# Kernel optimization log

Hardware: AMD Instinct MI355X
Metric: run time of the kernel (lower is better)

Reference implementation:

```python
"""Hybrid decoder trunk: DEPTH layers, each a single gated mixer sub-layer.

Inputs: x (BATCH, SEQ, D_MODEL) f32, c (BATCH, D_MODEL) f32 per-sequence conditioning,
positions (BATCH, SEQ) int32 absolute positions (per-sequence offset + arange).
Each layer: adaLN (shift, scale, gate from c) around pre-RMSNorm; ONE combined input
projection whose columns are partitioned among three parallel causal mixers:
  A) HGRN2 gated linear recurrence with state expansion (chunkwise),
  B) DSA-style sparse attention: lightweight relu indexer -> per-query top-k -> gathered MQA
     softmax attention with QK-norm and rotary,
  C) S5-style complex-diagonal MIMO state-space layer (associative scan) + GLU.
Each branch output is multiplied by its own SiLU gate path, projected to D_MODEL, merged by
per-channel sigmoid gates (one per branch, computed from the normalised input), then one
output projection and adaLN-gated residual add. Output: (BATCH, SEQ, D_MODEL).
"""
import math
import jax, jax.numpy as jnp
from jax import lax

D_MODEL = 1024
BATCH = 8
SEQ = 2048
DEPTH = 4

BRANCH_WIDTH = 512
N_BRANCH = 3
EPS = 1e-6
NEG_BIG = -1e30
HG_HEADS = 4
HG_DIM = 128
HG_CHUNK = 64
AT_HEADS = 4
AT_DIM = 128
IDX_HEADS = 8
IDX_DIM = 64
TOPK_MAX = 256
Q_BLOCK = 128
ROPE_THETA = 10000.0
S5_GROUP = 16
S5_GROUPS = BRANCH_WIDTH // S5_GROUP
S5_STATE = 64

IN_SPLITS = (
    HG_HEADS * HG_DIM, HG_HEADS * HG_DIM, HG_HEADS * HG_DIM, BRANCH_WIDTH,
    AT_HEADS * AT_DIM, AT_DIM, AT_DIM, BRANCH_WIDTH,
    IDX_HEADS * IDX_DIM, IDX_DIM, IDX_HEADS,
    BRANCH_WIDTH, BRANCH_WIDTH,
    N_BRANCH * D_MODEL,
)
N_IN = 4 * BRANCH_WIDTH + (2 * BRANCH_WIDTH + 2 * AT_DIM) + (IDX_HEADS * IDX_DIM + IDX_DIM + IDX_HEADS) + 2 * BRANCH_WIDTH + N_BRANCH * D_MODEL


def rms_norm(x, g):
    x32 = x.astype(jnp.float32)
    r = lax.rsqrt(jnp.mean(x32 * x32, axis=-1, keepdims=True) + EPS)
    return (x32 * r).astype(x.dtype) * g


def rope_tables(positions, dim):
    inv_freq = ROPE_THETA ** (-jnp.arange(0, dim, 2, dtype=jnp.float32) / dim)
    ang = positions.astype(jnp.float32)[..., None] * inv_freq
    return jnp.cos(ang)[:, :, None, :], jnp.sin(ang)[:, :, None, :]


def apply_rope(x, cos, sin):
    half = x.shape[-1] // 2
    x1 = x[..., :half].astype(jnp.float32)
    x2 = x[..., half:].astype(jnp.float32)
    out = jnp.concatenate([x1 * cos - x2 * sin, x2 * cos + x1 * sin], axis=-1)
    return out.astype(x.dtype)


def split_cols(p):
    out = []
    o = 0
    for n in IN_SPLITS:
        out.append(p[..., o:o + n])
        o += n
    return out


def hgrn2_mixer(q, fz, i, lb, onorm_g):
    """q, fz, i: (B,S,H*d); lb: (H*d,) lower bound. Returns (B,S,H*d)."""
    B, S, W = q.shape
    C = HG_CHUNK
    NC = S // C
    lb = lb.astype(jnp.float32)
    sg = jax.nn.sigmoid(fz.astype(jnp.float32))
    f = lb + (1.0 - lb) * sg
    log_f = jnp.log(jnp.maximum(f, 1e-30))
    k = 1.0 - f

    def to_chunks(a):
        return a.astype(jnp.float32).reshape(B, NC, C, HG_HEADS, HG_DIM).transpose(1, 0, 3, 2, 4)

    tri = jnp.tril(jnp.ones((C, C), dtype=bool))[None, None, :, :, None]

    def step(state, inp):
        qc, kc, vc, lfc = inp
        b = jnp.cumsum(lfc, axis=2)
        o_inter = jnp.einsum('bhtd,bhde->bhte', qc * jnp.exp(b), state)
        diff = b[:, :, :, None, :] - b[:, :, None, :, :]
        decay = jnp.where(tri, jnp.exp(jnp.where(tri, diff, 0.0)), 0.0)
        scores = jnp.einsum('bhtd,bhsd,bhtsd->bhts', qc, kc, decay)
        o_intra = jnp.einsum('bhts,bhse->bhte', scores, vc)
        b_last = b[:, :, -1:, :]
        k_dec = kc * jnp.exp(b_last - b)
        state = jnp.exp(b_last[:, :, 0, :])[..., None] * state + jnp.einsum('bhsd,bhse->bhde', k_dec, vc)
        return state, o_inter + o_intra

    state0 = jnp.zeros((B, HG_HEADS, HG_DIM, HG_DIM), jnp.float32)
    _, o = lax.scan(step, state0, (to_chunks(q), to_chunks(k), to_chunks(i), to_chunks(log_f)))
    o = o.transpose(1, 0, 3, 2, 4).reshape(B, S, HG_HEADS, HG_DIM).astype(q.dtype)
    o = rms_norm(o, onorm_g)
    return o.reshape(B, S, W)


def dsa_mixer(q, k, v, iq, ik, iw, positions, qn_g, kn_g):
    """q: (B,S,H*dh), k/v: (B,S,dh) shared head, iq: (B,S,HI*di), ik: (B,S,di), iw: (B,S,HI)."""
    B, S, _ = q.shape
    topk = min(TOPK_MAX, S // 4)
    NB = S // Q_BLOCK
    cos, sin = rope_tables(positions, AT_DIM)
    cos_i, sin_i = rope_tables(positions, IDX_DIM)
    q = apply_rope(rms_norm(q.reshape(B, S, AT_HEADS, AT_DIM), qn_g), cos, sin)
    k = apply_rope(rms_norm(k[:, :, None, :], kn_g), cos, sin)[:, :, 0, :]
    iq = apply_rope(iq.reshape(B, S, IDX_HEADS, IDX_DIM), cos_i, sin_i)
    ik = apply_rope(ik[:, :, None, :], cos_i, sin_i)[:, :, 0, :]
    scale = 1.0 / math.sqrt(AT_DIM)
    key_pos = jnp.arange(S)

    def blocks(a):
        return jnp.moveaxis(a.reshape((B, NB, Q_BLOCK) + a.shape[2:]), 1, 0)

    def one_block(args):
        qb, iqb, iwb, blk = args
        qpos = blk * Q_BLOCK + jnp.arange(Q_BLOCK)
        rel = jax.nn.relu(jnp.einsum('bqhd,bsd->bqhs', iqb, ik).astype(jnp.float32))
        isc = jnp.einsum('bqhs,bqh->bqs', rel, iwb.astype(jnp.float32))
        causal = key_pos[None, :] <= qpos[:, None]
        isc = jnp.where(causal[None], isc, NEG_BIG)
        _, idx = lax.top_k(isc, topk)
        ksel = jax.vmap(lambda kk, ii: kk[ii])(k, idx)
        vsel = jax.vmap(lambda vv, ii: vv[ii])(v, idx)
        logits = jnp.einsum('bqhd,bqkd->bqhk', qb, ksel).astype(jnp.float32) * scale
        valid = idx <= qpos[None, :, None]
        logits = jnp.where(valid[:, :, None, :], logits, NEG_BIG)
        p = jax.nn.softmax(logits, axis=-1).astype(v.dtype)
        return jnp.einsum('bqhk,bqkd->bqhd', p, vsel)

    out = lax.map(one_block, (blocks(q), blocks(iq), blocks(iw), jnp.arange(NB)))
    return jnp.moveaxis(out, 0, 1).reshape(B, S, AT_HEADS * AT_DIM)


def s5_mixer(u, a_re, a_im, log_dt, b_re, b_im, c_re, c_im, d_skip, glu_w, glu_b):
    """u: (B,S,W) with W = G*16 channels; one 64-dim complex diagonal state per group."""
    B, S, W = u.shape
    f32 = jnp.float32
    ug = u.astype(f32).reshape(B, S, S5_GROUPS, S5_GROUP)
    a_re = a_re.astype(f32); a_im = a_im.astype(f32)
    dt = jnp.exp(log_dt.astype(f32))[:, None]
    mag = jnp.exp(a_re * dt)
    ang = a_im * dt
    abar_re = mag * jnp.cos(ang)
    abar_im = mag * jnp.sin(ang)
    nr = abar_re - 1.0
    ni = abar_im
    den = a_re * a_re + a_im * a_im
    fr = (nr * a_re + ni * a_im) / den
    fi = (ni * a_re - nr * a_im) / den
    b_re = b_re.astype(f32); b_im = b_im.astype(f32)
    bbar_re = fr[..., None] * b_re - fi[..., None] * b_im
    bbar_im = fr[..., None] * b_im + fi[..., None] * b_re
    bu_re = jnp.einsum('bsgc,gpc->bsgp', ug, bbar_re)
    bu_im = jnp.einsum('bsgc,gpc->bsgp', ug, bbar_im)
    ar_t = jnp.broadcast_to(abar_re, bu_re.shape)
    ai_t = jnp.broadcast_to(abar_im, bu_re.shape)

    def combine(e1, e2):
        a1r, a1i, b1r, b1i = e1
        a2r, a2i, b2r, b2i = e2
        return (a2r * a1r - a2i * a1i,
                a2r * a1i + a2i * a1r,
                a2r * b1r - a2i * b1i + b2r,
                a2r * b1i + a2i * b1r + b2i)

    _, _, xr, xi = lax.associative_scan(combine, (ar_t, ai_t, bu_re, bu_im), axis=1)
    y = (jnp.einsum('gcp,bsgp->bsgc', c_re.astype(f32), xr)
         - jnp.einsum('gcp,bsgp->bsgc', c_im.astype(f32), xi))
    y = y.reshape(B, S, W) + d_skip.astype(f32) * u.astype(f32)
    y = jax.nn.gelu(y).astype(u.dtype)
    return y * jax.nn.sigmoid(y @ glu_w + glu_b)


def hybrid_layer(x, c, lb, ada_w, ada_b, norm_g, w_in, hg_onorm_g, at_qnorm_g, at_knorm_g,
                 s5_a_re, s5_a_im, s5_log_dt, s5_b_re, s5_b_im, s5_c_re, s5_c_im, s5_d,
                 s5_glu_w, s5_glu_b, w_branch, w_out, positions):
    B, S, D = x.shape
    mod = jax.nn.silu(c) @ ada_w + ada_b
    shift, scale, gate = jnp.split(mod[:, None, :], 3, axis=-1)
    h = rms_norm(x, norm_g) * (1.0 + scale) + shift
    proj = h @ w_in
    (hg_q, hg_f, hg_i, hg_g, at_q, at_k, at_v, at_g,
     ix_q, ix_k, ix_w, s5_u, s5_g, merge_g) = split_cols(proj)
    ya = hgrn2_mixer(hg_q, hg_f, hg_i, lb, hg_onorm_g) * jax.nn.silu(hg_g)
    yb = dsa_mixer(at_q, at_k, at_v, ix_q, ix_k, ix_w, positions, at_qnorm_g, at_knorm_g) * jax.nn.silu(at_g)
    yc = s5_mixer(s5_u, s5_a_re, s5_a_im, s5_log_dt, s5_b_re, s5_b_im, s5_c_re, s5_c_im,
                  s5_d, s5_glu_w, s5_glu_b) * jax.nn.silu(s5_g)
    ys = jnp.stack([ya, yb, yc], axis=2)
    yd = jnp.einsum('bsnw,nwd->bsnd', ys, w_branch)
    gates = jax.nn.sigmoid(merge_g).reshape(B, S, N_BRANCH, D)
    merged = jnp.einsum('bsnd,bsnd->bsd', gates, yd)
    return x + gate * (merged @ w_out)


def setup_inputs(seed: int = 0) -> dict:
    key = jax.random.key(seed)
    ks = jax.random.split(key, 26)
    f32 = jnp.float32
    L, D, W, G, P = DEPTH, D_MODEL, BRANCH_WIDTH, S5_GROUPS, S5_STATE
    nrm = lambda k, shape, s: jax.random.normal(k, shape, f32) * s
    x = nrm(ks[0], (BATCH, SEQ, D), 1.0)
    c = nrm(ks[1], (BATCH, D), 1.0)
    offsets = jax.random.randint(ks[2], (BATCH, 1), 0, 1024, dtype=jnp.int32)
    positions = (offsets + jnp.arange(SEQ, dtype=jnp.int32)[None, :]).astype(jnp.int32)
    n_idx = jnp.arange(P, dtype=f32)
    return {
        "x": x,
        "c": c,
        "positions": positions,
        "ada_w": nrm(ks[3], (L, D, 3 * D), 0.5 * D ** -0.5),
        "ada_b": nrm(ks[4], (L, 3 * D), 0.02),
        "norm_g": 1.0 + nrm(ks[5], (L, D), 0.01),
        "w_in": nrm(ks[6], (L, D, N_IN), D ** -0.5),
        "hg_lb_logits": nrm(ks[7], (L, HG_HEADS * HG_DIM), 0.1),
        "hg_onorm_g": 1.0 + nrm(ks[8], (L, HG_DIM), 0.01),
        "at_qnorm_g": 1.0 + nrm(ks[9], (L, AT_DIM), 0.01),
        "at_knorm_g": 1.0 + nrm(ks[10], (L, AT_DIM), 0.01),
        "s5_a_re": -0.5 + nrm(ks[11], (L, G, P), 0.01),
        "s5_a_im": math.pi * n_idx[None, None, :] + nrm(ks[12], (L, G, P), 0.01),
        "s5_log_dt": jax.random.uniform(ks[13], (L, G), f32, math.log(1e-3), math.log(1e-1)),
        "s5_b_re": nrm(ks[14], (L, G, P, S5_GROUP), (2.0 * S5_GROUP) ** -0.5),
        "s5_b_im": nrm(ks[15], (L, G, P, S5_GROUP), (2.0 * S5_GROUP) ** -0.5),
        "s5_c_re": nrm(ks[16], (L, G, S5_GROUP, P), (2.0 * P) ** -0.5),
        "s5_c_im": nrm(ks[17], (L, G, S5_GROUP, P), (2.0 * P) ** -0.5),
        "s5_d": nrm(ks[18], (L, W), 1.0),
        "s5_glu_w": nrm(ks[19], (L, W, W), W ** -0.5),
        "s5_glu_b": nrm(ks[20], (L, W), 0.02),
        "w_branch": nrm(ks[21], (L, N_BRANCH, W, D), W ** -0.5),
        "w_out": nrm(ks[22], (L, D, D), D ** -0.5),
    }


def reference(x, c, positions, ada_w, ada_b, norm_g, w_in, hg_lb_logits, hg_onorm_g,
              at_qnorm_g, at_knorm_g, s5_a_re, s5_a_im, s5_log_dt, s5_b_re, s5_b_im,
              s5_c_re, s5_c_im, s5_d, s5_glu_w, s5_glu_b, w_branch, w_out):
    p = jax.nn.softmax(hg_lb_logits.astype(jnp.float32), axis=0)
    lb_all = jnp.cumsum(p, axis=0) - p[0:1]
    for l in range(DEPTH):
        x = hybrid_layer(x, c, lb_all[l], ada_w[l], ada_b[l], norm_g[l], w_in[l], hg_onorm_g[l],
                         at_qnorm_g[l], at_knorm_g[l], s5_a_re[l], s5_a_im[l], s5_log_dt[l],
                         s5_b_re[l], s5_b_im[l], s5_c_re[l], s5_c_im[l], s5_d[l],
                         s5_glu_w[l], s5_glu_b[l], w_branch[l], w_out[l], positions)
    return x
```

## Files before the change

### kernel.hip

```cpp
#include <hip/hip_runtime.h>
#include <hip/hip_cooperative_groups.h>
#include <hip/hip_fp16.h>
#include <cstdio>
namespace cg = cooperative_groups;

constexpr int D = 1024, NB = 8, S = 2048, T = NB * S, NL = 4, W = 512, NIN = 8008, NPK = 8192;
constexpr int C_S5U = 3912, C_MG = 4936;
constexpr float EPS = 1e-6f;
constexpr int LDS_BYTES = 135168;
#define LAS __attribute__((address_space(3)))
typedef _Float16 h8 __attribute__((ext_vector_type(8)));
typedef _Float16 h2 __attribute__((ext_vector_type(2)));
typedef float f32x4 __attribute__((ext_vector_type(4)));
typedef unsigned u32x4 __attribute__((ext_vector_type(4)));

struct Params {
    const float *x, *c; const int* pos;
    const float *ada_w, *ada_b, *norm_g, *w_in, *lb_logits, *onorm_g, *qn_g, *kn_g;
    const float *a_re, *a_im, *log_dt, *b_re, *b_im, *c_re, *c_im, *s5_d, *glu_w, *glu_b, *w_branch, *w_out;
    float* out;
    float *mod, *lb, *abar, *bbar, *ropeA, *ropeI;
    __half *win16, *wb16, *wo16, *wglu16;
    __half *h16, *q16, *v16, *hgg16, *atq16, *atk16, *atv16, *atg16, *ixq16, *ixk16, *s5u16, *s5g16, *mg16, *ys, *ypre16, *merged16;
    float *lf32, *ixw32, *mp32; unsigned* dbg; unsigned* mask; unsigned* xbar; __half *kf16, *vf16, *ikf16; __half* stT16; float* dec32; float *pw, *sg, *e32; __half *kmat16, *hs16, *gs16, *x16;
};

__device__ __forceinline__ float sigmoid_f(float v) { return 1.f / (1.f + expf(-v)); }
__device__ __forceinline__ float silu_f(float v) { return v / (1.f + expf(-v)); }
__device__ __forceinline__ float gelu_tanh_f(float v) { return 0.5f * v * (1.f + tanhf(0.7978845608028654f * (v + 0.044715f * v * v * v))); }
__device__ __forceinline__ float wave_sum(float v) {
#pragma unroll
    for (int o = 32; o > 0; o >>= 1) v += __shfl_xor(v, o);
    return v;
}
__device__ __forceinline__ void lds_fence() { asm volatile("s_waitcnt lgkmcnt(0)" ::: "memory"); }
__device__ __forceinline__ int tidx() { int t = threadIdx.x; asm volatile("" : "+v"(t)); return t; }

__device__ void phase0(const Params& p) {
    const size_t gtid = (size_t)blockIdx.x * blockDim.x + tidx(), nth = (size_t)gridDim.x * blockDim.x;
    {
        for (size_t i = gtid; i < (size_t)NL * 3072 * 8; i += nth) {
            const int col = (int)(i % 3072), ksl = (int)((i / 3072) % 8), l = (int)(i / (3072 * 8));
            const float* w = p.ada_w + ((size_t)l * 1024 + ksl * 128) * 3072 + col;
            float acc[NB];
#pragma unroll
            for (int b = 0; b < NB; ++b) acc[b] = ksl == 0 ? p.ada_b[l * 3072 + col] : 0.f;
#pragma unroll 4
            for (int k = 0; k < 128; ++k) {
                const float wv = w[(size_t)k * 3072];
#pragma unroll
                for (int b = 0; b < NB; ++b) { const float cv = p.c[b * 1024 + ksl * 128 + k]; acc[b] += (cv / (1.f + __expf(-cv))) * wv; }
            }
#pragma unroll
            for (int b = 0; b < NB; ++b) atomicAdd(p.mod + ((size_t)l * NB + b) * 3072 + col, acc[b]);
        }
    }
    for (size_t i = gtid; i < 512; i += nth) {
        float lg[NL], mx = -1e30f;
#pragma unroll
        for (int l = 0; l < NL; ++l) { lg[l] = p.lb_logits[l * 512 + i]; mx = fmaxf(mx, lg[l]); }
        float s = 0.f;
#pragma unroll
        for (int l = 0; l < NL; ++l) { lg[l] = expf(lg[l] - mx); s += lg[l]; }
        float cum = 0.f;
#pragma unroll
        for (int l = 0; l < NL; ++l) { const float pr = lg[l] / s; cum += pr; p.lb[l * 512 + i] = cum - lg[0] / s; }
    }
    for (size_t i = gtid; i < (size_t)NL * 32 * 64; i += nth) {
        const int lg = (int)(i / 64);
        const double dt = exp((double)p.log_dt[lg]);
        const double are = p.a_re[i], aim = p.a_im[i];
        const double mag = exp(are * dt), ang = aim * dt;
        const double abr = mag * cos(ang), abi = mag * sin(ang);
        const double nr = abr - 1.0, ni = abi, den = are * are + aim * aim;
        const double fr = (nr * are + ni * aim) / den, fi = (ni * are - nr * aim) / den;
        p.abar[i * 2] = (float)abr; p.abar[i * 2 + 1] = (float)abi;
        for (int c = 0; c < 16; ++c) {
            const double br = p.b_re[i * 16 + c], bi = p.b_im[i * 16 + c];
            p.bbar[(i * 16 + c) * 2] = (float)(fr * br - fi * bi);
            p.bbar[(i * 16 + c) * 2 + 1] = (float)(fr * bi + fi * br);
        }
    }
    for (size_t i = gtid; i < (size_t)T * 64; i += nth) {
        const int t = (int)(i / 64), j = (int)(i % 64);
        const double inv = pow(10000.0, -(double)(2 * j) / 128.0);
        const double ang = (double)p.pos[t] * inv;
        p.ropeA[i * 2] = (float)cos(ang); p.ropeA[i * 2 + 1] = (float)sin(ang);
    }
    for (size_t i = gtid; i < (size_t)T * 32; i += nth) {
        const int t = (int)(i / 32), j = (int)(i % 32);
        const double inv = pow(10000.0, -(double)(2 * j) / 64.0);
        const double ang = (double)p.pos[t] * inv;
        p.ropeI[i * 2] = (float)cos(ang); p.ropeI[i * 2 + 1] = (float)sin(ang);
    }
}

__device__ __forceinline__ unsigned pk2(float a, float b) { h2 v = {(_Float16)a, (_Float16)b}; return __builtin_bit_cast(unsigned, v); }
__device__ void phase_h(const Params& p, int l) {
    const float* xin = l == 0 ? p.x : p.out;
    const int w = tidx() >> 6, lane = tidx() & 63;
    for (int row = blockIdx.x * 8 + w; row < T; row += gridDim.x * 8) {
        const int b = row / S;
        const float* xr = xin + (size_t)row * D;
        float4 v[4]; float ss = 0.f;
#pragma unroll
        for (int i = 0; i < 4; ++i) { v[i] = *(const float4*)(xr + i * 256 + lane * 4); ss += v[i].x * v[i].x + v[i].y * v[i].y + v[i].z * v[i].z + v[i].w * v[i].w; }
        ss = wave_sum(ss);
        const float r = rsqrtf(ss * (1.f / D) + EPS);
        const float* md = p.mod + ((size_t)l * NB + b) * 3072;
#pragma unroll
        for (int i = 0; i < 4; ++i) {
            const int k = i * 256 + lane * 4;
            const float4 g = *(const float4*)(p.norm_g + l * D + k), sh = *(const float4*)(md + k), sc = *(const float4*)(md + D + k);
            uint2 o;
            o.x = pk2(v[i].x * r * g.x * (1.f + sc.x) + sh.x, v[i].y * r * g.y * (1.f + sc.y) + sh.y);
            o.y = pk2(v[i].z * r * g.z * (1.f + sc.z) + sh.z, v[i].w * r * g.w * (1.f + sc.w) + sh.w);
            *(uint2*)(p.h16 + (size_t)row * D + k) = o;
        }
    }
}
template <class CM>
__device__ void conv_transpose(const float* __restrict__ src, int ldsrc, int K, __half* __restrict__ dst, int N, CM colmap, float* lds, int part, int nparts) {
    float (*ts)[65] = (float (*)[65])lds;
    const int tid = tidx(), nkt = K / 64, nnt = N / 64;
    for (int tile = part; tile < nkt * nnt; tile += nparts) {
        const int kt = tile % nkt, nt = tile / nkt, k0 = kt * 64, n0 = nt * 64;
        __syncthreads();
#pragma unroll
        for (int i = 0; i < 8; ++i) {
            const int idx = tid + 512 * i, k = idx >> 6, n = idx & 63;
            const int sc = colmap(n0 + n);
            ts[k][n] = sc >= 0 ? src[(size_t)(k0 + k) * ldsrc + sc] : 0.f;
        }
        __syncthreads();
        const int n = tid >> 3, k8 = (tid & 7) * 8;
        u32x4 w;
        { h2 a = {(_Float16)ts[k8 + 0][n], (_Float16)ts[k8 + 1][n]}; w.x = __builtin_bit_cast(unsigned, a); }
        { h2 a = {(_Float16)ts[k8 + 2][n], (_Float16)ts[k8 + 3][n]}; w.y = __builtin_bit_cast(unsigned, a); }
        { h2 a = {(_Float16)ts[k8 + 4][n], (_Float16)ts[k8 + 5][n]}; w.z = __builtin_bit_cast(unsigned, a); }
        { h2 a = {(_Float16)ts[k8 + 6][n], (_Float16)ts[k8 + 7][n]}; w.w = __builtin_bit_cast(unsigned, a); }
        *(u32x4*)(dst + (size_t)(n0 + n) * K + k0 + k8) = w;
    }
}
struct CmIdent { __device__ int operator()(int n) const { return n; } };
struct CmWin { __device__ int operator()(int n) const { return n < C_S5U ? n : (n < 4096 ? -1 : n - 184); } };

__device__ void conv_layer(const Params& p, int l, float* lds) {
    conv_transpose(p.w_in + (size_t)l * D * NIN, NIN, D, p.win16, NPK, CmWin(), lds, blockIdx.x, gridDim.x);
    for (int n = 0; n < 3; ++n)
        conv_transpose(p.w_branch + ((size_t)l * 3 + n) * W * D, D, W, p.wb16 + (size_t)n * D * W, D, CmIdent(), lds, blockIdx.x, gridDim.x);
    conv_transpose(p.w_out + (size_t)l * D * D, D, D, p.wo16, D, CmIdent(), lds, blockIdx.x, gridDim.x);
    conv_transpose(p.glu_w + (size_t)l * W * W, W, W, p.wglu16, W, CmIdent(), lds, blockIdx.x, gridDim.x);
    __syncthreads();
}
namespace pg {
constexpr int BM = 256, BK = 64, HALF = 128, HTB = HALF * BK * 2, STAGE_BYTES = 8 * HTB, NXCD = 8, WGM = 8;
__device__ __forceinline__ int lds_byte(int r, int c) { const int st = (r >> 4) * 2 + (c >> 5), rr = r & 15, cc = c & 31, ob = rr * 64 + cc * 2; return st * 1024 + (ob ^ (((ob >> 9) & 1) << 5)); }
__device__ __forceinline__ void stage_rc(int b, int& R, int& C) { const int st = b / 1024, sb = b % 1024, swz = sb ^ (((sb >> 9) & 1) << 5); R = (st >> 1) * 16 + swz / 64; C = (st & 1) * 32 + (swz % 64) / 2; }
__device__ __forceinline__ int perm32(int rho) { const int n = rho >> 4, i = rho & 15; return 8 * (i >> 2) + 4 * n + (i & 3); }
struct Unit { int pm, pn, aux; const char* A; const char* B; };
__device__ __forceinline__ void tile_of(int L, int nM, int nN, int& pm, int& pn) {
    const int nwg = nM * nN; int wgid = L;
    { const int q = nwg / NXCD, r = nwg % NXCD, xcd = wgid % NXCD, off = wgid / NXCD; wgid = (xcd < r ? xcd * (q + 1) : r * (q + 1) + (xcd - r) * q) + off; }
    const int nig = WGM * nN, gid = wgid / nig, fm = gid * WGM, gsz = (nM - fm) < WGM ? (nM - fm) : WGM;
    pm = fm + ((wgid % nig) % gsz); pn = (wgid % nig) / gsz;
}
template <class Epi, class Sched>
__device__ __forceinline__ void gemm_phase(LAS unsigned char* lds, const int K, const Sched& S, const Epi& E) {
    int tid = tidx();
    const int wid = __builtin_amdgcn_readfirstlane(tid >> 6), lane = tid & 63, wr = wid >> 2, wc = wid & 3, fr = lane & 15, fq = lane >> 4;
    const int nt = K / BK;
    unsigned voffA[2], voffB[2];
#pragma unroll
    for (int i = 0; i < 2; ++i) { int R, C; stage_rc(tid * 16 + i * 8192, R, C); const int Rb = Epi::PERM ? ((R & ~31) + perm32(R & 31)) : R;
        voffA[i] = (unsigned)(R * K + C) * 2u; voffB[i] = (unsigned)(Rb * K + C) * 2u; }
    const size_t kstep = (size_t)(BK * 2);
    const size_t hstep = (size_t)HALF * K * 2;
    const unsigned ldsw = (unsigned)wid * 1024u;
    const int aoff = lds_byte(wr * 64 + fr, fq * 8), boff = lds_byte(wc * 32 + fr, fq * 8);
#define PG_SA(b, h) (((b) * 2 + (h)) * HTB)
#define PG_SB(b, h) ((4 + (b) * 2 + (h)) * HTB)
#define PG_STAGE(bufoff, gbase, voff) do { _Pragma("unroll") for (int _i = 0; _i < 2; ++_i) \
        __builtin_amdgcn_global_load_lds((const unsigned*)((const char*)(gbase) + (voff)[_i]), (LAS unsigned*)(lds + (bufoff) + ldsw + _i * 8192), 16, 0, 0); } while (0)
#define PG_LDA(dst, b, h) do { _Pragma("unroll") for (int m = 0; m < 4; ++m) _Pragma("unroll") for (int k = 0; k < 2; ++k) dst[m][k] = *(const LAS h8*)(lds + PG_SA(b, h) + aoff + m * 2048 + k * 1024); } while (0)
#define PG_LDB(dst, b, h) do { _Pragma("unroll") for (int n = 0; n < 2; ++n) _Pragma("unroll") for (int k = 0; k < 2; ++k) dst[n][k] = *(const LAS h8*)(lds + PG_SB(b, h) + boff + n * 2048 + k * 1024); } while (0)
#define PG_MMA(ai, bj, At, Bt) do { __builtin_amdgcn_s_setprio(1); _Pragma("unroll") for (int m = 0; m < 4; ++m) _Pragma("unroll") for (int n = 0; n < 2; ++n) _Pragma("unroll") for (int k = 0; k < 2; ++k) \
        acc[ai][bj][m][n] = __builtin_amdgcn_mfma_f32_16x16x32_f16(Bt[n][k], At[m][k], acc[ai][bj][m][n], 0, 0, 0); __builtin_amdgcn_s_setprio(0); } while (0)
#define PG_WAIT_V(n) asm volatile("s_waitcnt vmcnt(" #n ")" ::: "memory")
#define PG_WAIT_L(n) asm volatile("s_waitcnt lgkmcnt(" #n ")" ::: "memory")
#define PG_BAR __builtin_amdgcn_s_barrier()
#define PG_SCHED __builtin_amdgcn_sched_barrier(0)
    Unit cur, nxt; int ui = 0;
    if (!S.next(0, cur)) return;
    f32x4 acc[2][2][4][2];
#pragma unroll
    for (int a = 0; a < 2; ++a)
#pragma unroll
        for (int b = 0; b < 2; ++b)
#pragma unroll
            for (int m = 0; m < 4; ++m)
#pragma unroll
                for (int n = 0; n < 2; ++n) acc[a][b][m][n] = (f32x4){0.f, 0.f, 0.f, 0.f};
    h8 At[4][2], B0[2][2], B1[2][2];
    const char* cA = cur.A; const char* cB = cur.B;
    PG_STAGE(PG_SB(0, 0), cB, voffB); PG_STAGE(PG_SA(0, 0), cA, voffA); PG_STAGE(PG_SB(0, 1), cB + hstep, voffB); PG_STAGE(PG_SA(0, 1), cA + hstep, voffA);
    if (wr == 1) PG_BAR;
    PG_WAIT_V(4); PG_BAR;
    PG_STAGE(PG_SB(1, 0), cB + kstep, voffB); PG_STAGE(PG_SA(1, 0), cA + kstep, voffA); PG_STAGE(PG_SB(1, 1), cB + hstep + kstep, voffB);
    PG_WAIT_V(6); PG_BAR;
    for (;;) {
        const bool has_next = S.next(ui + 1, nxt);
        const char* nA = has_next ? nxt.A : cA; const char* nB = has_next ? nxt.B : cB;
        for (int t = 0; t < nt; t += 2) {
            const bool last = (t == nt - 2);
            const char* a1 = cA + (size_t)(t + 1) * kstep;
            const char* a2 = last ? nA : cA + (size_t)(t + 2) * kstep; const char* b2 = last ? nB : cB + (size_t)(t + 2) * kstep;
            const char* a3 = a2 + kstep; const char* b3 = b2 + kstep;
            PG_LDB(B0, 0, 0); PG_SCHED; PG_LDA(At, 0, 0); PG_STAGE(PG_SA(1, 1), a1 + hstep, voffA);
            PG_WAIT_L(8); PG_BAR; PG_WAIT_L(0); PG_MMA(0, 0, At, B0); PG_BAR; PG_SCHED;
            PG_LDB(B1, 0, 1); PG_STAGE(PG_SB(0, 0), b2, voffB);
            PG_BAR; PG_WAIT_L(0); PG_MMA(0, 1, At, B1); PG_BAR;
            PG_LDA(At, 0, 1); PG_STAGE(PG_SA(0, 0), a2, voffA);
            PG_BAR; PG_WAIT_L(0); PG_MMA(1, 0, At, B0); PG_BAR; PG_SCHED;
            PG_STAGE(PG_SB(0, 1), b2 + hstep, voffB);
            PG_WAIT_V(6); PG_BAR; PG_MMA(1, 1, At, B1); PG_BAR;
            PG_LDB(B0, 1, 0); PG_SCHED; PG_LDA(At, 1, 0); PG_STAGE(PG_SA(0, 1), a2 + hstep, voffA);
            PG_WAIT_L(8); PG_BAR; PG_WAIT_L(0); PG_MMA(0, 0, At, B0); PG_BAR; PG_SCHED;
            PG_LDB(B1, 1, 1); PG_STAGE(PG_SB(1, 0), b3, voffB);
            PG_BAR; PG_WAIT_L(0); PG_MMA(0, 1, At, B1); PG_BAR;
            PG_LDA(At, 1, 1); PG_STAGE(PG_SA(1, 0), a3, voffA);
            PG_BAR; PG_WAIT_L(0); PG_MMA(1, 0, At, B0); PG_BAR; PG_SCHED;
            PG_STAGE(PG_SB(1, 1), b3 + hstep, voffB);
            PG_WAIT_V(6); PG_BAR; PG_MMA(1, 1, At, B1); PG_BAR;
        }
        E(acc, cur, wr, wc, fr, fq);
        if (!has_next) break;
        if constexpr (!Epi::KEEP_ACC) {
#pragma unroll
        for (int a = 0; a < 2; ++a)
#pragma unroll
            for (int b = 0; b < 2; ++b)
#pragma unroll
                for (int m = 0; m < 4; ++m)
#pragma unroll
                    for (int n = 0; n < 2; ++n) acc[a][b][m][n] = (f32x4){0.f, 0.f, 0.f, 0.f};
        }
        cur = nxt; cA = nA; cB = nB; ++ui;
    }
    PG_WAIT_V(0);
    if (wr == 0) PG_BAR;
    PG_BAR;
#undef PG_SA
#undef PG_SB
#undef PG_STAGE
#undef PG_LDA
#undef PG_LDB
#undef PG_MMA
#undef PG_WAIT_V
#undef PG_WAIT_L
#undef PG_BAR
#undef PG_SCHED
}
}
__device__ __forceinline__ float fsig(float v) { return 1.f / (1.f + __expf(-v)); }
__device__ __forceinline__ float fsilu(float v) { return v / (1.f + __expf(-v)); }
__device__ __forceinline__ u32x4 pack8(const f32x4 a, const f32x4 b) {
    const h8 v = {(_Float16)a[0], (_Float16)a[1], (_Float16)a[2], (_Float16)a[3], (_Float16)b[0], (_Float16)b[1], (_Float16)b[2], (_Float16)b[3]};
    return __builtin_bit_cast(u32x4, v);
}
__device__ __forceinline__ void unpack8(const u32x4 w, float (&o)[8]) {
    const h8 v = __builtin_bit_cast(h8, w);
#pragma unroll
    for (int j = 0; j < 8; ++j) o[j] = (float)v[j];
}
struct SchedPlain {
    const char* A; const char* B; int nM, nN, G, c, K;
    __device__ bool next(int i, pg::Unit& u) const {
        const long L = (long)i * G + c; if (L >= (long)nM * nN) return false;
        pg::tile_of((int)L, nM, nN, u.pm, u.pn); u.aux = 0;
        u.A = A + (size_t)u.pm * 256 * K * 2; u.B = B + (size_t)u.pn * 256 * K * 2; return true;
    }
};
struct SchedMerge {
    const char* ys; const char* wb; int G, c;
    __device__ bool next(int i, pg::Unit& u) const {
        const int r = i / 3, n = i - 3 * r; const long L = (long)r * G + c; if (L >= 64 * 4) return false;
        pg::tile_of((int)L, 64, 4, u.pm, u.pn); u.aux = n;
        u.A = ys + ((size_t)n * T + (size_t)u.pm * 256) * W * 2; u.B = wb + ((size_t)n * D + (size_t)u.pn * 256) * W * 2; return true;
    }
};

template <int ACT> __device__ __forceinline__ f32x4 actv(f32x4 v) {
    if (ACT == 1) { for (int j = 0; j < 4; ++j) v[j] = fsilu(v[j]); }
    if (ACT == 2) { for (int j = 0; j < 4; ++j) v[j] = fsig(v[j]); }
    return v;
}
template <int ACT> __device__ __forceinline__ void st16(const f32x4 (&acc)[2][2][4][2], __half* base, int ld, int c8, int bj0, int bj1) {
#pragma unroll
    for (int ai = 0; ai < 2; ++ai)
#pragma unroll
        for (int m = 0; m < 4; ++m) {
            __half* rowp = base + (size_t)(ai * 128 + m * 16) * ld + c8;
#pragma unroll
            for (int bj = 0; bj < 2; ++bj) if (bj >= bj0 && bj < bj1)
                *(u32x4*)(rowp + (bj - bj0) * 128) = pack8(actv<ACT>(acc[ai][bj][m][0]), actv<ACT>(acc[ai][bj][m][1]));
        }
}
struct EpiProj {
    static constexpr bool PERM = true, KEEP_ACC = false;
    __half *q16, *v16, *hgg16, *atq16, *atk16, *atv16, *atg16, *ixq16, *ixk16, *s5u16, *s5g16, *mg16; float *lf32, *ixw32; const float* lb;
    __device__ __forceinline__ void operator()(f32x4 (&acc)[2][2][4][2], const pg::Unit& u, int wr, int wc, int fr, int fq) const {
        const size_t row0 = (size_t)u.pm * 256 + wr * 64 + fr; const int c8 = wc * 32 + 8 * fq, pn = u.pn;
        if (pn < 2)        st16<0>(acc, q16 + row0 * W + pn * 256, W, c8, 0, 2);
        else if (pn < 4) {
            const int cb = (pn - 2) * 256 + c8;
#pragma unroll
            for (int bj = 0; bj < 2; ++bj) {
                const f32x4 l0 = *(const f32x4*)(lb + cb + bj * 128), l1 = *(const f32x4*)(lb + cb + bj * 128 + 4);
#pragma unroll
                for (int ai = 0; ai < 2; ++ai)
#pragma unroll
                    for (int m = 0; m < 4; ++m) {
                        f32x4 a = acc[ai][bj][m][0], b = acc[ai][bj][m][1];
#pragma unroll
                        for (int j = 0; j < 4; ++j) { a[j] = __logf(fmaxf(l0[j] + (1.f - l0[j]) * fsig(a[j]), 1e-30f)); b[j] = __logf(fmaxf(l1[j] + (1.f - l1[j]) * fsig(b[j]), 1e-30f)); }
                        float* o = lf32 + (row0 + ai * 128 + m * 16) * W + cb + bj * 128;
                        *(f32x4*)o = a; *(f32x4*)(o + 4) = b;
                    }
            }
        }
        else if (pn < 6)   st16<0>(acc, v16 + row0 * W + (pn - 4) * 256, W, c8, 0, 2);
        else if (pn < 8)   st16<1>(acc, hgg16 + row0 * W + (pn - 6) * 256, W, c8, 0, 2);
        else if (pn < 10)  st16<0>(acc, atq16 + row0 * W + (pn - 8) * 256, W, c8, 0, 2);
        else if (pn == 10) { st16<0>(acc, atk16 + row0 * 128, 128, c8, 0, 1); st16<0>(acc, atv16 + row0 * 128, 128, c8, 1, 2); }
        else if (pn < 13)  st16<1>(acc, atg16 + row0 * W + (pn - 11) * 256, W, c8, 0, 2);
        else if (pn < 15)  st16<0>(acc, ixq16 + row0 * W + (pn - 13) * 256, W, c8, 0, 2);
        else if (pn == 15) {
            if (wc < 2) {
#pragma unroll
                for (int ai = 0; ai < 2; ++ai)
#pragma unroll
                    for (int m = 0; m < 4; ++m) *(u32x4*)(ixk16 + (row0 + ai * 128 + m * 16) * 64 + c8) = pack8(acc[ai][0][m][0], acc[ai][0][m][1]);
            } else if (wc == 2 && fq == 0) {
#pragma unroll
                for (int ai = 0; ai < 2; ++ai)
#pragma unroll
                    for (int m = 0; m < 4; ++m) { float* o = ixw32 + (row0 + ai * 128 + m * 16) * 8; *(f32x4*)o = acc[ai][0][m][0]; *(f32x4*)(o + 4) = acc[ai][0][m][1]; }
            }
        }
        else if (pn < 18)  st16<0>(acc, s5u16 + row0 * W + (pn - 16) * 256, W, c8, 0, 2);
        else if (pn < 20)  st16<1>(acc, s5g16 + row0 * W + (pn - 18) * 256, W, c8, 0, 2);
        else {
            int lane = fq * 16 + fr;
            asm volatile("" : "+v"(lane));
            __half* base = mg16 + ((((size_t)u.pm * 12 + (pn - 20)) * 8 + wr * 4 + wc) * 16) * 512 + lane * 8;
#pragma unroll
            for (int ai = 0; ai < 2; ++ai)
#pragma unroll
                for (int m = 0; m < 4; ++m)
#pragma unroll
                    for (int bj = 0; bj < 2; ++bj)
                        *(u32x4*)(base + ((ai * 4 + m) * 2 + bj) * 512) = pack8(actv<2>(acc[ai][bj][m][0]), actv<2>(acc[ai][bj][m][1]));
        }
    }
};
struct EpiGlu {
    static constexpr bool PERM = true, KEEP_ACC = false;
    const __half* ypre16; const __half* s5g16; const float* bias; __half* yc; float* raw;
    __device__ __forceinline__ void operator()(f32x4 (&acc)[2][2][4][2], const pg::Unit& u, int wr, int wc, int fr, int fq) const {
        const size_t row0 = (size_t)u.pm * 256 + wr * 64 + fr; const int c0 = u.pn * 256 + wc * 32 + 8 * fq;
#pragma unroll
        for (int bj = 0; bj < 2; ++bj) {
            const int col = c0 + bj * 128;
            const f32x4 b0 = *(const f32x4*)(bias + col), b1 = *(const f32x4*)(bias + col + 4);
#pragma unroll
            for (int ai = 0; ai < 2; ++ai)
#pragma unroll
                for (int m = 0; m < 4; ++m) {
                    const size_t off = (row0 + ai * 128 + m * 16) * W + col;
                    float y[8], g[8]; unpack8(*(const u32x4*)(ypre16 + off), y); unpack8(*(const u32x4*)(s5g16 + off), g);
                    f32x4 a = acc[ai][bj][m][0] + b0, b = acc[ai][bj][m][1] + b1;
                    if (raw) { *(f32x4*)(raw + (row0 + ai * 128 + m * 16) * D + col) = acc[ai][bj][m][0]; *(f32x4*)(raw + (row0 + ai * 128 + m * 16) * D + col + 4) = acc[ai][bj][m][1]; }
#pragma unroll
                    for (int j = 0; j < 4; ++j) { a[j] = y[j] * fsig(a[j]) * g[j]; b[j] = y[4 + j] * fsig(b[j]) * g[4 + j]; }
                    *(u32x4*)(yc + off) = pack8(a, b);
                }
        }
    }
};
struct EpiMerge {
    static constexpr bool PERM = true, KEEP_ACC = true;
    const __half* mg16; __half* merged16;
    __device__ __forceinline__ void operator()(f32x4 (&acc)[2][2][4][2], const pg::Unit& u, int wr, int wc, int fr, int fq) const {
        const size_t row0 = (size_t)u.pm * 256 + wr * 64 + fr; const int c0 = u.pn * 256 + wc * 32 + 8 * fq, n = u.aux;
        int lofs = ((wr * 4 + wc) * 16) * 512 + (fq * 16 + fr) * 8;
        asm volatile("" : "+v"(lofs));
#pragma unroll
        for (int ai = 0; ai < 2; ++ai)
#pragma unroll
            for (int m = 0; m < 4; ++m)
#pragma unroll
                for (int bj = 0; bj < 2; ++bj) {
                    const size_t r = row0 + ai * 128 + m * 16; const int col = c0 + bj * 128;
                    const size_t goff = (size_t)lofs + ((ai * 4 + m) * 2 + bj) * 512;
                    float g[8]; unpack8(*(const u32x4*)(mg16 + ((size_t)u.pm * 12 + n * 4 + u.pn) * 16 * 8 * 512 + goff), g);
#pragma unroll
                    for (int j = 0; j < 8; ++j) g[j] = fmaxf(g[j], 1e-4f);
                    f32x4 a = acc[ai][bj][m][0], b = acc[ai][bj][m][1];
                    if (n < 2) {
                        float gn[8]; unpack8(*(const u32x4*)(mg16 + ((size_t)u.pm * 12 + (n + 1) * 4 + u.pn) * 16 * 8 * 512 + goff), gn);
#pragma unroll
                        for (int j = 0; j < 4; ++j) { a[j] *= g[j] * __builtin_amdgcn_rcpf(fmaxf(gn[j], 1e-4f)); b[j] *= g[4 + j] * __builtin_amdgcn_rcpf(fmaxf(gn[4 + j], 1e-4f)); }
                        acc[ai][bj][m][0] = a; acc[ai][bj][m][1] = b;
                    } else {
#pragma unroll
                        for (int j = 0; j < 4; ++j) { a[j] *= g[j]; b[j] *= g[4 + j]; }
                        *(u32x4*)(merged16 + r * D + col) = pack8(a, b);
                        acc[ai][bj][m][0] = (f32x4){0.f, 0.f, 0.f, 0.f}; acc[ai][bj][m][1] = (f32x4){0.f, 0.f, 0.f, 0.f};
                    }
                }
    }
};
struct EpiOut {
    static constexpr bool PERM = false, KEEP_ACC = false;
    const float* xin; float* out; const float* gate;
    __device__ __forceinline__ void operator()(f32x4 (&acc)[2][2][4][2], const pg::Unit& u, int wr, int wc, int fr, int fq) const {
        const size_t row0 = (size_t)u.pm * 256 + wr * 64 + fr; const int c0 = u.pn * 256 + wc * 32 + 4 * fq;
        const int b = (u.pm * 256) / S;
#pragma unroll
        for (int bj = 0; bj < 2; ++bj)
#pragma unroll
            for (int n = 0; n < 2; ++n) {
                const int col = c0 + bj * 128 + n * 16;
                const f32x4 gv = *(const f32x4*)(gate + (size_t)b * 3072 + col);
#pragma unroll
                for (int ai = 0; ai < 2; ++ai)
#pragma unroll
                    for (int m = 0; m < 4; ++m) {
                        const size_t off = (row0 + ai * 128 + m * 16) * D + col;
                        *(f32x4*)(out + off) = *(const f32x4*)(xin + off) + gv * acc[ai][bj][m][n];
                    }
            }
    }
};
constexpr float QSCALE = 0.08838834764831845f * 1.4426950408889634f;
__device__ void phase_fix(const Params& p, int l, float* lds) {
    {
        __half* tl = (__half*)lds;
        const int tid = tidx();
        for (int tile = blockIdx.x; tile < T / 64; tile += gridDim.x) {
            const int t0 = tile * 64, b = t0 / S, s0 = t0 % S;
            __syncthreads();
            for (int i = tid; i < 64 * 64; i += 512) { const int tt = i >> 6, e2 = (i & 63) * 2; *(h2*)(tl + tt * 130 + e2) = *(const h2*)(p.atv16 + (size_t)(t0 + tt) * 128 + e2); }
            __syncthreads();
#pragma unroll
            for (int rep = 0; rep < 2; ++rep) {
                const int ch = tid + 512 * rep;
                const int ln = ch & 63, s2 = (ch >> 6) & 1, et = (ch >> 7) & 3, ktl = ch >> 9, colv = ln & 31, hf = ln >> 5;
                h8 v;
#pragma unroll
                for (int j = 0; j < 8; ++j) v[j] = __builtin_bit_cast(_Float16, tl[(ktl * 32 + 16 * s2 + 8 * (j >> 2) + 4 * hf + (j & 3)) * 130 + 32 * et + colv]);
                *(h8*)(p.vf16 + ((((size_t)(b * 64 + (s0 >> 5) + ktl) * 4 + et) * 2 + s2) * 64 + ln) * 8) = v;
            }
        }
        __syncthreads();
    }
    const int w = tidx() >> 6, lane = tidx() & 63;
    __half* wl = (__half*)lds + w * 192;
    for (int t = blockIdx.x * 8 + w; t < T; t += gridDim.x * 8) {
        const int b = t / S, s = t % S, kt = s >> 5, colk = s & 31;
        const float cA = p.ropeA[((size_t)t * 64 + lane) * 2], sA = p.ropeA[((size_t)t * 64 + lane) * 2 + 1];
        for (int hh = 0; hh < 5; ++hh) {
            __half* q = hh < 4 ? p.atq16 + (size_t)t * W + hh * 128 : p.atk16 + (size_t)t * 128;
            const float* g = hh < 4 ? p.qn_g + l * 128 : p.kn_g + l * 128;
            const float x1 = __half2float(q[lane]), x2 = __half2float(q[64 + lane]);
            const float ss = wave_sum(x1 * x1 + x2 * x2);
            const float r = rsqrtf(ss * (1.f / 128.f) + EPS) * (hh < 4 ? QSCALE : 1.f);
            const float a = x1 * r * g[lane], b2 = x2 * r * g[64 + lane];
            const __half o1 = __float2half(a * cA - b2 * sA), o2 = __float2half(b2 * cA + a * sA);
            if (hh < 4) { q[lane] = o1; q[64 + lane] = o2; } else { wl[lane] = o1; wl[64 + lane] = o2; }
        }
        if (lane < 32) {
            const __half* q = p.ixk16 + (size_t)t * 64;
            const float cI = p.ropeI[((size_t)t * 32 + lane) * 2], sI = p.ropeI[((size_t)t * 32 + lane) * 2 + 1];
            const float x1 = __half2float(q[lane]), x2 = __half2float(q[32 + lane]);
            wl[128 + lane] = __float2half(x1 * cI - x2 * sI); wl[160 + lane] = __float2half(x2 * cI + x1 * sI);
        }
        for (int i = 0; i < 4; ++i) {
            const int idx = lane + 64 * i, hh = idx >> 5, j = idx & 31;
            __half* q = p.ixq16 + (size_t)t * W + hh * 64;
            const float cI = p.ropeI[((size_t)t * 32 + j) * 2], sI = p.ropeI[((size_t)t * 32 + j) * 2 + 1];
            const float x1 = __half2float(q[j]), x2 = __half2float(q[32 + j]);
            q[j] = __float2half(x1 * cI - x2 * sI); q[32 + j] = __float2half(x2 * cI + x1 * sI);
        }
        lds_fence();
        if (lane < 16) {
            const h8 v = *(const h8*)(wl + lane * 8);
            *(h8*)(p.kf16 + ((((size_t)(b * 64 + kt) * 8 + (lane >> 1)) * 64) + (lane & 1) * 32 + colk) * 8) = v;
        } else if (lane < 24) {
            const int c2 = lane - 16;
            const h8 v = *(const h8*)(wl + 128 + c2 * 8);
            *(h8*)(p.ikf16 + ((((size_t)(b * 64 + kt) * 4 + (c2 >> 1)) * 64) + (c2 & 1) * 32 + colk) * 8) = v;
        }
        lds_fence();
    }
}

__device__ __forceinline__ unsigned f2key(float f) { const unsigned u = __float_as_uint(f); return (u & 0x80000000u) ? ~u : (u | 0x80000000u); }
typedef float f32x16 __attribute__((ext_vector_type(16)));
typedef _Float16 h4 __attribute__((ext_vector_type(4)));
__device__ void dsa_select(const Params& p, int b, int q0, float* lds) {
    const int tid = tidx(), w = tid >> 6, lane = tid & 63, half = lane >> 5, col = lane & 31;
    float* sc = lds;
    {
        const int wq = w & 3, par = w >> 2;
        const int blk = col >> 2, wi = col & 3, ql = 2 * (blk & 1) + (blk >> 2), head = 4 * ((blk >> 1) & 1) + wi;
        const __half* qrow = p.ixq16 + (size_t)(b * S + q0 + wq * 4 + ql) * W + head * 64 + 8 * half;
        h8 af[4];
#pragma unroll
        for (int ks = 0; ks < 4; ++ks) af[ks] = *(const h8*)(qrow + 16 * ks);
        const int qa = wq * 4 + 2 * half;
        float iw0[8], iw1[8];
#pragma unroll
        for (int hh = 0; hh < 8; ++hh) { iw0[hh] = p.ixw32[(size_t)(b * S + q0 + qa) * 8 + hh]; iw1[hh] = p.ixw32[(size_t)(b * S + q0 + qa + 1) * 8 + hh]; }
        const int ntiles = (q0 + 15) / 32 + 1;
        const __half* ikb = p.ikf16 + (size_t)b * 64 * 4 * 512 + lane * 8;
        h8 bc[4];
        if (par < ntiles) {
#pragma unroll
            for (int ks = 0; ks < 4; ++ks) bc[ks] = *(const h8*)(ikb + ((size_t)par * 4 + ks) * 512);
        }
        for (int kt = par; kt < ntiles; kt += 2) {
            const int key = kt * 32 + col;
            const int ktn = kt + 2 < ntiles ? kt + 2 : kt;
            h8 bn[4];
#pragma unroll
            for (int ks = 0; ks < 4; ++ks) bn[ks] = *(const h8*)(ikb + ((size_t)ktn * 4 + ks) * 512);
            f32x16 acc;
#pragma unroll
            for (int r = 0; r < 16; ++r) acc[r] = 0.f;
#pragma unroll
            for (int ks = 0; ks < 4; ++ks) acc = __builtin_amdgcn_mfma_f32_32x32x16_f16(af[ks], bc[ks], acc, 0, 0, 0);
            float s0 = 0.f, s1 = 0.f;
#pragma unroll
            for (int r = 0; r < 8; ++r) { s0 += fmaxf(acc[r], 0.f) * iw0[r]; s1 += fmaxf(acc[8 + r], 0.f) * iw1[r]; }
            sc[qa * 2048 + key] = key <= q0 + qa ? s0 : -INFINITY;
            sc[(qa + 1) * 2048 + key] = key <= q0 + qa + 1 ? s1 : -INFINITY;
#pragma unroll
            for (int ks = 0; ks < 4; ++ks) bc[ks] = bn[ks];
        }
        for (int i = ntiles * 32 + tid; i < 2048; i += 512) {
#pragma unroll
            for (int q = 0; q < 16; ++q) sc[q * 2048 + i] = -INFINITY;
        }
    }
    __syncthreads();
    for (int qq = 0; qq < 2; ++qq) {
        const int ql = 2 * w + qq, qi = q0 + ql;
        const float* scl = sc + ql * 2048;
        const bool all = qi + 1 <= 256;
        unsigned key[32];
#pragma unroll
        for (int i = 0; i < 32; ++i) key[i] = f2key(scl[lane + 64 * i]);
        unsigned tge = 0x00800000u;
        int rrem = 0; bool split = false;
        if (!all) {
            unsigned prefix = 0; bool exact = false;
#pragma unroll 1
            for (int bit = 31; bit >= 0; --bit) {
                const unsigned cand = prefix | (1u << bit);
                int c = 0, cl = 0;
#pragma unroll
                for (int i = 0; i < 12; ++i) c += __popcll(__ballot(key[i] >= cand));
#pragma unroll
                for (int i = 12; i < 32; ++i) cl += (key[i] >= cand) ? 1 : 0;
#pragma unroll
                for (int bb = 0; bb < 5; ++bb) c += __popcll(__ballot((cl >> bb) & 1)) << bb;
                if (c >= 256) prefix = cand;
                if (c == 256) { exact = true; break; }
            }
            tge = prefix;
            if (!exact) {
                int cge = 0, cgt = 0;
#pragma unroll
                for (int i = 0; i < 32; ++i) { cge += __popcll(__ballot(key[i] >= prefix)); cgt += __popcll(__ballot(key[i] > prefix)); }
                if (cge > 256) { split = true; tge = prefix + 1u; rrem = 256 - cgt; }
            }
        }
        const unsigned long long lt = (1ull << lane) - 1ull;
        unsigned mylo = 0, myhi = 0;
        if (!split) {
#pragma unroll
            for (int i = 0; i < 32; ++i) {
                const unsigned long long m2 = __ballot(key[i] >= tge);
                if (lane == i) { mylo = (unsigned)m2; myhi = (unsigned)(m2 >> 32); }
            }
        } else {
#pragma unroll 1
            for (int i = 0; i < 32; ++i) {
                const unsigned k = f2key(scl[lane + 64 * i]);
                const bool eq = k == tge - 1u;
                const unsigned long long m = __ballot(eq);
                const bool sl = (k >= tge) || (eq && __popcll(m & lt) < rrem);
                rrem -= __popcll(m); if (rrem < 0) rrem = 0;
                const unsigned long long m2 = __ballot(sl);
                if (lane == i) { mylo = (unsigned)m2; myhi = (unsigned)(m2 >> 32); }
            }
        }
        if (lane < 32) *(uint2*)(p.mask + (size_t)(b * S + qi) * 64 + 2 * lane) = make_uint2(mylo, myhi);
    }
    __syncthreads();
}

__device__ void dsa_attend(const Params& p, int b, int g) {
    const int lane = tidx() & 63, half = lane >> 5, col = lane & 31;
    const int q0 = 8 * g, qi = q0 + (col >> 2), hd = col & 3;
    const __half* qp = p.atq16 + (size_t)(b * S + qi) * W + hd * 128 + 8 * half;
    h8 qf[8];
#pragma unroll
    for (int ks = 0; ks < 8; ++ks) qf[ks] = *(const h8*)(qp + 16 * ks);
    f32x16 o[4];
#pragma unroll
    for (int et = 0; et < 4; ++et)
#pragma unroll
        for (int r = 0; r < 16; ++r) o[et][r] = 0.f;
    float m = -INFINITY, l = 0.f;
    const int ntiles = (q0 + 7) / 32 + 1;
    const unsigned* mrow = p.mask + (size_t)(b * S + qi) * 64;
    const __half* kfb = p.kf16 + (size_t)b * 64 * 8 * 512 + lane * 8;
    const __half* vfb = p.vf16 + (size_t)b * 64 * 8 * 512 + lane * 8;
    h8 kA[8], kB[8];
#pragma unroll
    for (int ks = 0; ks < 8; ++ks) kA[ks] = *(const h8*)(kfb + (size_t)ks * 512);
#define DSA_TILE(kcur, knext, KT) do { \
        const int _kt = (KT), _ktn = _kt + 1 < ntiles ? _kt + 1 : _kt; \
        _Pragma("unroll") for (int ks = 0; ks < 8; ++ks) knext[ks] = *(const h8*)(kfb + ((size_t)_ktn * 8 + ks) * 512); \
        const unsigned mws = mrow[_kt] >> (4 * half); \
        f32x16 s; \
        _Pragma("unroll") for (int r = 0; r < 16; ++r) s[r] = 0.f; \
        _Pragma("unroll") for (int ks = 0; ks < 8; ++ks) s = __builtin_amdgcn_mfma_f32_32x32x16_f16(kcur[ks], qf[ks], s, 0, 0, 0); \
        h8 vf[8]; \
        _Pragma("unroll") for (int i = 0; i < 8; ++i) vf[i] = *(const h8*)(vfb + ((size_t)_kt * 8 + i) * 512); \
        float tmax = -INFINITY; \
        _Pragma("unroll") for (int r = 0; r < 16; ++r) { s[r] = (mws & (1u << ((r & 3) + 8 * (r >> 2)))) ? s[r] : -INFINITY; tmax = fmaxf(tmax, s[r]); } \
        tmax = fmaxf(tmax, __shfl_xor(tmax, 32)); \
        if (__any(tmax > m + 11.5f)) {          \
            const float mn = fmaxf(m, tmax), msf = mn == -INFINITY ? 0.f : mn; \
            const float cs = __builtin_amdgcn_exp2f(m - msf); \
            l *= cs; m = mn; \
            _Pragma("unroll") for (int et = 0; et < 4; ++et) _Pragma("unroll") for (int r = 0; r < 16; ++r) o[et][r] *= cs; \
        } \
        const float ms2 = m == -INFINITY ? 0.f : m; \
        float ps = 0.f; \
        _Pragma("unroll") for (int r = 0; r < 16; ++r) { s[r] = __builtin_amdgcn_exp2f(s[r] - ms2); ps += s[r]; } \
        l += ps; \
        h8 pb[2]; \
        _Pragma("unroll") for (int s2 = 0; s2 < 2; ++s2) _Pragma("unroll") for (int j = 0; j < 8; ++j) pb[s2][j] = (_Float16)s[8 * s2 + j]; \
        _Pragma("unroll") for (int et = 0; et < 4; ++et) _Pragma("unroll") for (int s2 = 0; s2 < 2; ++s2) \
            o[et] = __builtin_amdgcn_mfma_f32_32x32x16_f16(vf[et * 2 + s2], pb[s2], o[et], 0, 0, 0); \
    } while (0)
    int kt = 0;
#pragma unroll 1
    for (; kt + 1 < ntiles; kt += 2) { DSA_TILE(kA, kB, kt); DSA_TILE(kB, kA, kt + 1); }
    if (kt < ntiles) DSA_TILE(kA, kB, kt);
#undef DSA_TILE
    l += __shfl_xor(l, 32);
    const float inv = 1.f / l;
    __half* yb = p.ys + (size_t)T * W + (size_t)(b * S + qi) * W + hd * 128;
    const __half* gp = p.atg16 + (size_t)(b * S + qi) * W + hd * 128;
#pragma unroll
    for (int et = 0; et < 4; ++et)
#pragma unroll
        for (int r4 = 0; r4 < 4; ++r4) {
            const int e0 = 32 * et + 8 * r4 + 4 * half;
            const h4 gv = *(const h4*)(gp + e0);
            h4 ov;
#pragma unroll
            for (int j = 0; j < 4; ++j) ov[j] = (_Float16)(o[et][4 * r4 + j] * inv * (float)gv[j]);
            *(h4*)(yb + e0) = ov;
        }
}

typedef __bf16 bf8 __attribute__((ext_vector_type(8)));
constexpr int HG_QS = 136;
constexpr int HG_VS = 72;
__device__ __forceinline__ void hg_cumsum(const Params& p, int tok0, int hd, int tid, float* segt, float (&lf)[16], float (&bcs)[16], float& blast, float& bref) {
    const int d = tid & 127, seg = tid >> 7;
    float run = 0.f;
#pragma unroll
    for (int i = 0; i < 16; ++i) { lf[i] = p.lf32[(size_t)(tok0 + seg * 16 + i) * W + hd * 128 + d]; run += lf[i]; bcs[i] = run; }
    segt[seg * 128 + d] = run;
    __syncthreads();
    const float s0 = segt[d], s1 = segt[128 + d], s2 = segt[256 + d], s3 = segt[384 + d];
    const float off = seg == 0 ? 0.f : (seg == 1 ? s0 : (seg == 2 ? s0 + s1 : s0 + s1 + s2));
#pragma unroll
    for (int i = 0; i < 16; ++i) bcs[i] += off;
    blast = s0 + s1 + s2 + s3; bref = s0 + s1;
}
__device__ __forceinline__ void hg_load_vt(const Params& p, int tok0, int hd, int tid, __half* VT) {
    const int e = tid & 127, seg = tid >> 7;
    h8 v0, v1;
#pragma unroll
    for (int i = 0; i < 8; ++i) { v0[i] = __builtin_bit_cast(_Float16, p.v16[(size_t)(tok0 + seg * 16 + i) * W + hd * 128 + e]); v1[i] = __builtin_bit_cast(_Float16, p.v16[(size_t)(tok0 + seg * 16 + 8 + i) * W + hd * 128 + e]); }
    *(h8*)(VT + e * HG_VS + seg * 16) = v0; *(h8*)(VT + e * HG_VS + seg * 16 + 8) = v1;
}
__device__ void hg_pass1(const Params& p, int u, float* lds) {
    const int tid = tidx(), w = tid >> 6, lane = tid & 63, half = lane >> 5, col = lane & 31;
    const int c = u & 31, bh = u >> 5, hd = bh & 3, b = bh >> 2, tok0 = b * S + c * 64;
    __half* KH = (__half*)lds;
    __half* VT = KH + 128 * HG_VS;
    float* segt = (float*)(VT + 128 * HG_VS);
    __syncthreads();
    float lf[16], bcs[16], blast, bref;
    hg_cumsum(p, tok0, hd, tid, segt, lf, bcs, blast, bref);
    {
        const int d = tid & 127, seg = tid >> 7;
        h8 k0, k1;
#pragma unroll
        for (int i = 0; i < 8; ++i) { k0[i] = (_Float16)((1.f - __expf(lf[i])) * __expf(blast - bcs[i])); k1[i] = (_Float16)((1.f - __expf(lf[8 + i])) * __expf(blast - bcs[8 + i])); }
        *(h8*)(KH + d * HG_VS + seg * 16) = k0; *(h8*)(KH + d * HG_VS + seg * 16 + 8) = k1;
        if (seg == 0) p.dec32[(size_t)u * 128 + d] = __expf(blast);
    }
    hg_load_vt(p, tok0, hd, tid, VT);
    __syncthreads();
    const int dt = w >> 1;
    h8 af[4];
#pragma unroll
    for (int ks = 0; ks < 4; ++ks) af[ks] = *(const h8*)(KH + (dt * 32 + col) * HG_VS + 16 * ks + 8 * half);
#pragma unroll
    for (int ee = 0; ee < 2; ++ee) {
        const int et = (w & 1) * 2 + ee;
        f32x16 acc;
#pragma unroll
        for (int r = 0; r < 16; ++r) acc[r] = 0.f;
#pragma unroll
        for (int ks = 0; ks < 4; ++ks) acc = __builtin_amdgcn_mfma_f32_32x32x16_f16(af[ks], *(const h8*)(VT + (et * 32 + col) * HG_VS + 16 * ks + 8 * half), acc, 0, 0, 0);
        __half* dst = p.stT16 + ((size_t)u * 128 + et * 32 + col) * 128 + dt * 32 + 4 * half;
#pragma unroll
        for (int r4 = 0; r4 < 4; ++r4) { h4 o = {(_Float16)acc[4 * r4], (_Float16)acc[4 * r4 + 1], (_Float16)acc[4 * r4 + 2], (_Float16)acc[4 * r4 + 3]}; *(h4*)(dst + 8 * r4) = o; }
    }
}
__device__ void hg_scan(const Params& p) {
    const int gt = blockIdx.x * 512 + tidx();
    if (gt >= 32 * 128 * 16) return;
    const int d8 = (gt & 15) * 8, e = (gt >> 4) & 127, bh = gt >> 11;
    float s[8];
#pragma unroll
    for (int j = 0; j < 8; ++j) s[j] = 0.f;
    for (int c = 0; c < 32; ++c) {
        const size_t u = (size_t)bh * 32 + c;
        h8* ptr = (h8*)(p.stT16 + (u * 128 + e) * 128 + d8);
        const h8 t = *ptr;
        const f32x4 g0 = *(const f32x4*)(p.dec32 + u * 128 + d8), g1 = *(const f32x4*)(p.dec32 + u * 128 + d8 + 4);
        h8 o;
#pragma unroll
        for (int j = 0; j < 8; ++j) o[j] = (_Float16)s[j];
        *ptr = o;
#pragma unroll
        for (int j = 0; j < 4; ++j) { s[j] = g0[j] * s[j] + (float)t[j]; s[4 + j] = g1[j] * s[4 + j] + (float)t[4 + j]; }
    }
}
__device__ void hg_pass3(const Params& p, int l, int u, float* lds) {
    const int tid = tidx(), w = tid >> 6, lane = tid & 63, half = lane >> 5, col = lane & 31;
    const int c = u & 31, bh = u >> 5, hd = bh & 3, b = bh >> 2, tok0 = b * S + c * 64;
    __half* QI = (__half*)lds;
    __bf16* QM = (__bf16*)(QI + 64 * HG_QS);
    __bf16* KM = QM + 64 * HG_QS;
    __half* VT = (__half*)(KM + 64 * HG_QS);
    float* segt = (float*)(VT + 128 * HG_VS);
    float* part = segt + 512;
    __syncthreads();
    float lf[16], bcs[16], blast, bref;
    hg_cumsum(p, tok0, hd, tid, segt, lf, bcs, blast, bref);
    {
        const int d = tid & 127, seg = tid >> 7;
#pragma unroll
        for (int i = 0; i < 16; ++i) {
            const int tk = seg * 16 + i;
            const float q = __half2float(p.q16[(size_t)(tok0 + tk) * W + hd * 128 + d]);
            QI[tk * HG_QS + d] = __float2half(q * __expf(bcs[i]));
            QM[tk * HG_QS + d] = (__bf16)(q * __expf(bcs[i] - bref));
            KM[tk * HG_QS + d] = (__bf16)((1.f - __expf(lf[i])) * __expf(bref - bcs[i]));
        }
    }
    hg_load_vt(p, tok0, hd, tid, VT);
    __syncthreads();
    const int tt = w & 1, et = w >> 1;
    h8 pb[2][2];
    bf8 qm[8];
#pragma unroll
    for (int ks = 0; ks < 8; ++ks) qm[ks] = *(const bf8*)(QM + (tt * 32 + col) * HG_QS + 16 * ks + 8 * half);
#pragma unroll
    for (int st = 0; st < 2; ++st) {
        if (st <= tt) {
            f32x16 sacc;
#pragma unroll
            for (int r = 0; r < 16; ++r) sacc[r] = 0.f;
#pragma unroll
            for (int ks = 0; ks < 8; ++ks) sacc = __builtin_amdgcn_mfma_f32_32x32x16_bf16(*(const bf8*)(KM + (st * 32 + col) * HG_QS + 16 * ks + 8 * half), qm[ks], sacc, 0, 0, 0);
#pragma unroll
            for (int r = 0; r < 16; ++r) {
                const int sl = (r & 3) + 8 * (r >> 2) + 4 * half;
                const float v = (st < tt || sl <= col) ? sacc[r] : 0.f;
                pb[st][r >> 3][r & 7] = (_Float16)v;
            }
        } else {
#pragma unroll
            for (int j = 0; j < 8; ++j) { pb[st][0][j] = (_Float16)0.f; pb[st][1][j] = (_Float16)0.f; }
        }
    }
    f32x16 o;
#pragma unroll
    for (int r = 0; r < 16; ++r) o[r] = 0.f;
#pragma unroll
    for (int st = 0; st < 2; ++st) {
        if (st <= tt) {
#pragma unroll
            for (int s2 = 0; s2 < 2; ++s2) {
                const __half* vp = VT + (et * 32 + col) * HG_VS + st * 32 + 16 * s2 + 4 * half;
                const h4 v0 = *(const h4*)vp, v1 = *(const h4*)(vp + 8);
                const h8 vf = {v0[0], v0[1], v0[2], v0[3], v1[0], v1[1], v1[2], v1[3]};
                o = __builtin_amdgcn_mfma_f32_32x32x16_f16(vf, pb[st][s2], o, 0, 0, 0);
            }
        }
    }
    {
        const __half* sp = p.stT16 + ((size_t)u * 128 + et * 32 + col) * 128 + 8 * half;
#pragma unroll
        for (int ks = 0; ks < 8; ++ks) o = __builtin_amdgcn_mfma_f32_32x32x16_f16(*(const h8*)(sp + 16 * ks), *(const h8*)(QI + (tt * 32 + col) * HG_QS + 16 * ks + 8 * half), o, 0, 0, 0);
    }
    float ss = 0.f;
#pragma unroll
    for (int r = 0; r < 16; ++r) ss += o[r] * o[r];
    ss += __shfl_xor(ss, 32);
    if (half == 0) part[et * 64 + tt * 32 + col] = ss;
    __syncthreads();
    const int tk = tt * 32 + col;
    const float tot = part[tk] + part[64 + tk] + part[128 + tk] + part[192 + tk];
    const float rs = rsqrtf(tot * (1.f / 128.f) + EPS);
    const float* on = p.onorm_g + l * 128;
    const size_t ob = (size_t)(tok0 + tk) * W + hd * 128;
#pragma unroll
    for (int r4 = 0; r4 < 4; ++r4) {
        const int e0 = et * 32 + 8 * r4 + 4 * half;
        const h4 gv = *(const h4*)(p.hgg16 + ob + e0);
        const f32x4 nv = *(const f32x4*)(on + e0);
        h4 ov;
#pragma unroll
        for (int j = 0; j < 4; ++j) ov[j] = (_Float16)(o[4 * r4 + j] * rs * nv[j] * (float)gv[j]);
        *(h4*)(p.ys + ob + e0) = ov;
    }
}

constexpr int S5_UP = 1032;
__device__ void s5_pow_table(const Params& p) {
    const size_t gtid = (size_t)blockIdx.x * 512 + tidx(), nth = (size_t)gridDim.x * 512;
    for (size_t i = gtid; i < (size_t)NL * 32 * 64 * 65; i += nth) {
        const int tau = (int)(i % 65); const size_t lgp = i / 65; const int lg = (int)(lgp / 64);
        const double dt = exp((double)p.log_dt[lg]);
        const double are = p.a_re[lgp], aim = p.a_im[lgp];
        const double mag = exp(are * dt * tau), ang = aim * dt * tau;
        p.pw[i * 2] = (float)(mag * cos(ang)); p.pw[i * 2 + 1] = (float)(mag * sin(ang));
    }
    for (size_t i = gtid; i < (size_t)NL * 32; i += nth) {
        const float sgv = exp2f(rintf(-p.log_dt[i] * 1.4426950408889634f));
        p.sg[i * 2] = sgv; p.sg[i * 2 + 1] = 1.f / sgv;
    }
}
__device__ void s5_build_tables(const Params& p, int l, float* lds) {
    const size_t gtid = (size_t)blockIdx.x * 512 + tidx(), nth = (size_t)gridDim.x * 512;
    {
        float* Cr = lds; float* Ci = Cr + 16 * 65; float* Br = Ci + 16 * 65; float* Bi = Br + 64 * 17; float* Wr = Bi + 64 * 17; float* Wi = Wr + 16 * 64;
        const int tid = tidx();
        for (int item = blockIdx.x; item < 128; item += gridDim.x) {
            const int g = item >> 2, lq = item & 3; const size_t lg = (size_t)l * 32 + g;
            __syncthreads();
            for (int i = tid; i < 1024; i += 512) {
                const int c = i >> 6, s = i & 63; Cr[c * 65 + s] = p.c_re[(lg * 16 + c) * 64 + s]; Ci[c * 65 + s] = p.c_im[(lg * 16 + c) * 64 + s];
                const int s2 = i >> 4, cp = i & 15; Br[s2 * 17 + cp] = p.bbar[((lg * 64 + s2) * 16 + cp) * 2]; Bi[s2 * 17 + cp] = p.bbar[((lg * 64 + s2) * 16 + cp) * 2 + 1];
                const int ll = i >> 6; Wr[ll * 64 + s] = p.pw[((lg * 64 + s) * 65 + lq * 16 + ll) * 2]; Wi[ll * 64 + s] = p.pw[((lg * 64 + s) * 65 + lq * 16 + ll) * 2 + 1];
            }
            __syncthreads();
            const float sgv = p.sg[lg * 2];
#pragma unroll 1
            for (int k = 0; k < 8; ++k) {
                const int o = tid + 512 * k, cp = o & 15, c = (o >> 4) & 15, ll = o >> 8;
                float acc = 0.f;
#pragma unroll 8
                for (int s = 0; s < 64; ++s) {
                    const float cr = Cr[c * 65 + s], ci = Ci[c * 65 + s], wr = Wr[ll * 64 + s], wi = Wi[ll * 64 + s];
                    acc += (cr * wr - ci * wi) * Br[s * 17 + cp] - (cr * wi + ci * wr) * Bi[s * 17 + cp];
                }
                p.kmat16[(((size_t)g * 64 + lq * 16 + ll) * 16 + c) * 16 + cp] = __float2half(acc * sgv);
            }
        }
        __syncthreads();
    }
    for (size_t i8 = gtid; i8 < (size_t)32 * 128 * 1024 / 8; i8 += nth) {
        const size_t i = i8 * 8;
        const int cp0 = (int)(i & 15), sig = (int)((i >> 4) & 63), n = (int)((i >> 10) & 127), g = (int)(i >> 17);
        const size_t lg = (size_t)l * 32 + g; const int s = n & 63;
        const float wr = p.pw[((lg * 64 + s) * 65 + 63 - sig) * 2], wi = p.pw[((lg * 64 + s) * 65 + 63 - sig) * 2 + 1], sgv = p.sg[lg * 2];
        const float* bb = p.bbar + ((lg * 64 + s) * 16 + cp0) * 2;
        h8 o;
#pragma unroll
        for (int j = 0; j < 8; ++j) { const float br = bb[2 * j], bi = bb[2 * j + 1]; o[j] = (_Float16)((n < 64 ? wr * br - wi * bi : wr * bi + wi * br) * sgv); }
        *(h8*)(p.hs16 + i) = o;
    }
    for (size_t i8 = gtid; i8 < (size_t)32 * 1024 * 128 / 8; i8 += nth) {
        const size_t i = i8 * 8;
        const int n0 = (int)(i & 127), c = (int)((i >> 7) & 15), tau = (int)((i >> 11) & 63), g = (int)(i >> 17);
        const size_t lg = (size_t)l * 32 + g; const int s0 = n0 & 63;
        h8 o;
#pragma unroll
        for (int j = 0; j < 8; ++j) {
            const int s = s0 + j;
            const float cr = p.c_re[(lg * 16 + c) * 64 + s], ci = p.c_im[(lg * 16 + c) * 64 + s];
            const float wr = p.pw[((lg * 64 + s) * 65 + tau + 1) * 2], wi = p.pw[((lg * 64 + s) * 65 + tau + 1) * 2 + 1];
            o[j] = (_Float16)(n0 < 64 ? cr * wr - ci * wi : -(cr * wi + ci * wr));
        }
        *(h8*)(p.gs16 + i) = o;
    }
}
__device__ __forceinline__ void s5_load_u(const Params& p, int g, int b, int tid, __half* U) {
#pragma unroll
    for (int i = 0; i < 4; ++i) {
        const int idx = tid + 512 * i, ch = idx >> 6, sig = idx & 63;
        const h8* src = (const h8*)(p.s5u16 + (size_t)(b * S + ch * 64 + sig) * W + g * 16);
        const h8 a = src[0], c2 = src[1];
        *(h8*)(U + ch * S5_UP + sig * 16) = a; *(h8*)(U + ch * S5_UP + sig * 16 + 8) = c2;
    }
}
__device__ void s5_pass1(const Params& p, int g, int b, float* lds) {
    const int tid = tidx(), w = tid >> 6, lane = tid & 63, half = lane >> 5, col = lane & 31;
    __half* U = (__half*)lds;
    float* part = (float*)(U + 32 * S5_UP);
    __syncthreads();
    s5_load_u(p, g, b, tid, U);
    __syncthreads();
    const int nt = w & 3, sh = w >> 2;
    const __half* hp = p.hs16 + ((size_t)g * 128 + nt * 32 + col) * 1024 + 8 * half;
    const __half* up = U + col * S5_UP + 8 * half;
    f32x16 acc;
#pragma unroll
    for (int r = 0; r < 16; ++r) acc[r] = 0.f;
#pragma unroll 8
    for (int sig = sh * 32; sig < sh * 32 + 32; ++sig) acc = __builtin_amdgcn_mfma_f32_32x32x16_f16(*(const h8*)(hp + sig * 16), *(const h8*)(up + sig * 16), acc, 0, 0, 0);
    if (sh == 1) {
#pragma unroll
        for (int r = 0; r < 16; ++r) part[(nt * 16 + r) * 64 + lane] = acc[r];
    }
    __syncthreads();
    if (sh == 0) {
        float* ep = p.e32 + (((size_t)g * 8 + b) * 32 + col) * 128 + nt * 32 + 4 * half;
#pragma unroll
        for (int r4 = 0; r4 < 4; ++r4) {
            f32x4 o;
#pragma unroll
            for (int j = 0; j < 4; ++j) o[j] = acc[4 * r4 + j] + part[(nt * 16 + 4 * r4 + j) * 64 + lane];
            *(f32x4*)(ep + 8 * r4) = o;
        }
    }
}
__device__ void s5_scan(const Params& p, int l) {
    const int gt = blockIdx.x * 512 + tidx();
    if (gt >= 32 * 8 * 64) return;
    const int s = gt & 63, b = (gt >> 6) & 7, g = gt >> 9;
    const size_t lg = (size_t)l * 32 + g;
    const float ar = p.pw[((lg * 64 + s) * 65 + 64) * 2], ai = p.pw[((lg * 64 + s) * 65 + 64) * 2 + 1];
    float xr = 0.f, xi = 0.f;
    for (int c = 0; c < 32; ++c) {
        const size_t base = (((size_t)g * 8 + b) * 32 + c) * 128;
        p.x16[base + s] = __float2half(xr); p.x16[base + 64 + s] = __float2half(xi);
        const float er = p.e32[base + s], ei = p.e32[base + 64 + s];
        const float nr = ar * xr - ai * xi + er, ni = ar * xi + ai * xr + ei;
        xr = nr; xi = ni;
    }
}
__device__ void s5_pass3(const Params& p, int l, int g, int b, float* lds) {
    const int tid = tidx(), w = tid >> 6, lane = tid & 63, half = lane >> 5, col = lane & 31;
    __half* U = (__half*)lds;
    __half* KM = U + 32 * S5_UP;
    __syncthreads();
    s5_load_u(p, g, b, tid, U);
    for (int i = tid; i < 64 * 256 / 8; i += 512) *(h8*)(KM + i * 8) = *(const h8*)(p.kmat16 + (size_t)g * 64 * 256 + i * 8);
    __syncthreads();
    h8 xb[8];
    {
        const __half* xp = p.x16 + (((size_t)g * 8 + b) * 32 + col) * 128 + 8 * half;
#pragma unroll
        for (int ks = 0; ks < 8; ++ks) xb[ks] = *(const h8*)(xp + 16 * ks);
    }
    const float isg = p.sg[((size_t)l * 32 + g) * 2 + 1];
    const __half* up = U + col * S5_UP + 8 * half;
    const int cch = col & 15, tl = col >> 4;
#pragma unroll 1
    for (int rt = w; rt < 32; rt += 8) {
        f32x16 acc;
#pragma unroll
        for (int r = 0; r < 16; ++r) acc[r] = 0.f;
        const int tau = 2 * rt + tl;
#pragma unroll 2
        for (int sig = 0; sig <= 2 * rt + 1; ++sig) {
            const int lag = tau - sig;
            h8 a;
            if (lag >= 0) a = *(const h8*)(KM + (lag * 16 + cch) * 16 + 8 * half);
            else {
#pragma unroll
                for (int j = 0; j < 8; ++j) a[j] = (_Float16)0.f;
            }
            acc = __builtin_amdgcn_mfma_f32_32x32x16_f16(a, *(const h8*)(up + sig * 16), acc, 0, 0, 0);
        }
        const __half* gp = p.gs16 + ((size_t)g * 1024 + 2 * rt * 16 + col) * 128 + 8 * half;
#pragma unroll
        for (int ks = 0; ks < 8; ++ks) acc = __builtin_amdgcn_mfma_f32_32x32x16_f16(*(const h8*)(gp + 16 * ks), xb[ks], acc, 0, 0, 0);
#pragma unroll
        for (int r4 = 0; r4 < 4; ++r4) {
            const int tloc = r4 >> 1, c0 = 8 * (r4 & 1) + 4 * half;
            const int tk = 2 * rt + tloc;
            const h4 uv = *(const h4*)(U + col * S5_UP + tk * 16 + c0);
            const f32x4 dv = *(const f32x4*)(p.s5_d + l * W + g * 16 + c0);
            h4 ov;
#pragma unroll
            for (int j = 0; j < 4; ++j) ov[j] = (_Float16)gelu_tanh_f(acc[4 * r4 + j] * isg + dv[j] * (float)uv[j]);
            *(h4*)(p.ypre16 + (size_t)(b * S + col * 64 + tk) * W + g * 16 + c0) = ov;
        }
    }
}

__device__ void phase_mix1(const Params& p, int l, float* lds) {
    const int c = blockIdx.x, G = gridDim.x;
    phase_fix(p, l, lds);
    for (int u = c; u < 256; u += G) s5_pass1(p, u >> 3, u & 7, lds);
    for (int u = c; u < 1024; u += G) hg_pass1(p, u, lds);
}
__device__ void phase_mix2(const Params& p, int l, float* lds) {
    const int c = blockIdx.x, G = gridDim.x;
    s5_scan(p, l);
    hg_scan(p);
    __syncthreads();
    for (int it = c; it < NB * 64; it += G) { const int b = it >> 6, jp = it & 63; dsa_select(p, b, jp * 16, lds); dsa_select(p, b, (127 - jp) * 16, lds); }
}
__device__ void phase_mix3(const Params& p, int l, float* lds) {
    const int w = tidx() >> 6;
    for (int c = blockIdx.x; c < 256; c += gridDim.x) {
        const int b = c >> 5, cc = c & 31;
        const int g = w < 4 ? cc * 4 + w : 255 - (cc * 4 + (w - 4));
        dsa_attend(p, b, g);
    }
    for (int u = blockIdx.x; u < 256; u += gridDim.x) s5_pass3(p, l, u >> 3, u & 7, lds);
    for (int u = blockIdx.x; u < 1024; u += gridDim.x) hg_pass3(p, l, u, lds);
}

#define XB_TMO      128
#define XB_XCNT(j)  (256  + 64 * (j))
#define XB_XSUB(j)  (1280 + 64 * (j))
#define XB_XGEN(j)  (2304 + 64 * (j))
#define XB_TOP      3328
#define XB_TOPGEN   3392
#define XCD_BAR_WORDS 3456
#define XB_SPIN_CAP (1u << 22)
__device__ __forceinline__ unsigned xb_ld(unsigned* p)              { return __hip_atomic_load(p, __ATOMIC_RELAXED, __HIP_MEMORY_SCOPE_AGENT); }
__device__ __forceinline__ unsigned xb_add(unsigned* p, unsigned v) { return __hip_atomic_fetch_add(p, v, __ATOMIC_RELAXED, __HIP_MEMORY_SCOPE_AGENT); }
__device__ __forceinline__ unsigned xb_xcc_id() { return (unsigned)__builtin_amdgcn_s_getreg((3 << 11) | 20) & 0xFu; }
#define XB_SPIN(cond, bar) do { unsigned _sp = 0; while (cond) { __builtin_amdgcn_s_sleep(1); \
    if ((++_sp & 255u) == 0u) { if (xb_ld(&(bar)[XB_TMO])) break; if (_sp > XB_SPIN_CAP) { atomicAdd(&(bar)[XB_TMO], 1u); break; } } } } while (0)
struct XcdBarrier { unsigned* bar; unsigned x; volatile LAS unsigned* st; };
__device__ __forceinline__ XcdBarrier xcd_barrier_post(unsigned* bar, volatile LAS unsigned* st) {
    XcdBarrier b; b.bar = bar; b.x = xb_xcc_id(); b.st = st;
    if (threadIdx.x == 0) (void)xb_add(&bar[XB_XCNT(b.x)], 1u);
    return b;
}
__device__ __forceinline__ void xcd_barrier_complete(unsigned* bar, unsigned x, unsigned& nloc, unsigned& nx) {
    const unsigned G = gridDim.x * gridDim.y * gridDim.z;
    unsigned sum, cnt, mine, sp = 0u;
    for (;;) {
        sum = 0u; cnt = 0u; mine = 0u;
#pragma unroll
        for (unsigned j = 0; j < 16; ++j) { const unsigned c = xb_ld(&bar[XB_XCNT(j)]); sum += c; cnt += (c > 0u) ? 1u : 0u; mine = (j == x) ? c : mine; }
        if (sum == G) break;
        __builtin_amdgcn_s_sleep(1);
        if ((++sp & 255u) == 0u) { if (xb_ld(&bar[XB_TMO])) break; if (sp > XB_SPIN_CAP) { atomicAdd(&bar[XB_TMO], 1u); break; } }
    }
    nloc = mine > 0u ? mine : 1u; nx = cnt > 0u ? cnt : 1u;
}
__device__ __forceinline__ void xcd_barrier(const XcdBarrier& b) {
    asm volatile("s_waitcnt vmcnt(0)" ::: "memory");
    __syncthreads();
    if (threadIdx.x == 0) {
        unsigned* bar = b.bar;
        __builtin_amdgcn_s_waitcnt(0);
        unsigned nloc = b.st[0], nx = b.st[1];
        if (nloc == 0u) { xcd_barrier_complete(bar, b.x, nloc, nx); b.st[0] = nloc; b.st[1] = nx; }
        const unsigned old = xb_add(&bar[XB_XSUB(b.x)], 1u);
        const unsigned gen = old / nloc;
        if (old + 1u == (gen + 1u) * nloc) {
            __builtin_amdgcn_fence(__ATOMIC_RELEASE, "agent");
            asm volatile("s_waitcnt vmcnt(0)" ::: "memory");
            const unsigned og = xb_add(&bar[XB_TOP], 1u);
            const unsigned tg = og / nx;
            if (og + 1u == (tg + 1u) * nx) xb_add(&bar[XB_TOPGEN], 1u);
            else XB_SPIN(xb_ld(&bar[XB_TOPGEN]) == tg, bar);
            __builtin_amdgcn_fence(__ATOMIC_ACQUIRE, "agent");
            xb_add(&bar[XB_XGEN(b.x)], 1u);
            asm volatile("s_waitcnt vmcnt(0)" ::: "memory");
        } else {
            XB_SPIN(xb_ld(&bar[XB_XGEN(b.x)]) == gen, bar);
            __builtin_amdgcn_fence(__ATOMIC_ACQUIRE, "agent");
            asm volatile("s_waitcnt vmcnt(0)" ::: "memory");
        }
    }
    __syncthreads();
}

typedef const __attribute__((address_space(4))) Params* KParams;
#define PHASE_PARAMS() KParams _kp = (KParams)__builtin_amdgcn_kernarg_segment_ptr(); asm volatile("" : "+s"(_kp)); const Params& p = *(const Params*)_kp
__global__ void __launch_bounds__(512, 2) mega(Params p_unused) {
    extern __shared__ __attribute__((aligned(16))) float lds[];
    LAS unsigned char* ldsb = (LAS unsigned char*)lds;
    cg::grid_group grid = cg::this_grid();
    const int G = gridDim.x, c = blockIdx.x;
    __shared__ uint4 xb_words;
    if (threadIdx.x == 0) xb_words = make_uint4(0u, 0u, 0u, 0u);
    __syncthreads();
    XcdBarrier xbar;
    { PHASE_PARAMS(); xbar = xcd_barrier_post(p.xbar, (volatile LAS unsigned*)&xb_words); }
    { PHASE_PARAMS(); phase0(p); s5_pow_table(p); }
    grid.sync();
    for (int l = 0; l < NL; ++l) {
        { PHASE_PARAMS(); conv_layer(p, l, lds); phase_h(p, l); s5_build_tables(p, l, lds); }
        xcd_barrier(xbar);
        {
            PHASE_PARAMS();
            SchedPlain sc{(const char*)p.h16, (const char*)p.win16, 64, 32, G, c, D};
            EpiProj ep{p.q16, p.v16, p.hgg16, p.atq16, p.atk16, p.atv16, p.atg16, p.ixq16, p.ixk16, p.s5u16, p.s5g16, p.mg16, p.lf32, p.ixw32, p.lb + l * 512};
            pg::gemm_phase(ldsb, D, sc, ep);
        }
        xcd_barrier(xbar);
        { PHASE_PARAMS(); phase_mix1(p, l, lds); }
        xcd_barrier(xbar);
        { PHASE_PARAMS(); phase_mix2(p, l, lds); }
        xcd_barrier(xbar);
        { PHASE_PARAMS(); phase_mix3(p, l, lds); }
        xcd_barrier(xbar);
        {
            PHASE_PARAMS();
            SchedPlain sc{(const char*)p.ypre16, (const char*)p.wglu16, 64, 2, G, c, W};
            EpiGlu ep{p.ypre16, p.s5g16, p.glu_b + l * W, p.ys + (size_t)2 * T * W, nullptr};
            pg::gemm_phase(ldsb, W, sc, ep);
        }
        xcd_barrier(xbar);
        {
            PHASE_PARAMS();
            SchedMerge sc{(const char*)p.ys, (const char*)p.wb16, G, c};
            EpiMerge ep{p.mg16, p.merged16};
            pg::gemm_phase(ldsb, W, sc, ep);
        }
        xcd_barrier(xbar);
        {
            PHASE_PARAMS();
            SchedPlain sc{(const char*)p.merged16, (const char*)p.wo16, 64, 4, G, c, D};
            EpiOut ep{l == 0 ? p.x : p.out, p.out, p.mod + (size_t)l * NB * 3072 + 2 * D};
            pg::gemm_phase(ldsb, D, sc, ep);
        }
        xcd_barrier(xbar);
    }
}

extern "C" void kernel_launch(void* const* d_in, const int* in_sizes, int n_in,
                              void* d_out, int out_size, void* d_ws, size_t ws_size,
                              hipStream_t stream) {
    static int grid_blocks = 0;
    if (!grid_blocks) {
        int dev = 0, cus = 0, per_cu = 0;
        (void)hipGetDevice(&dev);
        (void)hipDeviceGetAttribute(&cus, hipDeviceAttributeMultiprocessorCount, dev);
        (void)hipFuncSetAttribute((const void*)mega, hipFuncAttributeMaxDynamicSharedMemorySize, LDS_BYTES);
        (void)hipOccupancyMaxActiveBlocksPerMultiprocessor(&per_cu, mega, 512, LDS_BYTES);
        if (per_cu > 1) per_cu = 1;
        grid_blocks = cus * per_cu;
    }
    Params p{};
    const float* const* in = (const float* const*)d_in;
    p.x = in[0]; p.c = in[1]; p.pos = (const int*)d_in[2];
    p.ada_w = in[3]; p.ada_b = in[4]; p.norm_g = in[5]; p.w_in = in[6]; p.lb_logits = in[7]; p.onorm_g = in[8]; p.qn_g = in[9]; p.kn_g = in[10];
    p.a_re = in[11]; p.a_im = in[12]; p.log_dt = in[13]; p.b_re = in[14]; p.b_im = in[15]; p.c_re = in[16]; p.c_im = in[17]; p.s5_d = in[18];
    p.glu_w = in[19]; p.glu_b = in[20]; p.w_branch = in[21]; p.w_out = in[22];
    p.out = (float*)d_out;
    char* ws = (char*)d_ws; size_t off = 0;
    auto take = [&](size_t bytes) { char* q = ws + off; off += (bytes + 255) & ~(size_t)255; return q; };
    const size_t TW2 = (size_t)T * W * 2;
    p.mod = (float*)take((size_t)NL * NB * 3072 * 4);
    p.lb = (float*)take((size_t)NL * 512 * 4);
    p.abar = (float*)take((size_t)NL * 32 * 64 * 2 * 4);
    p.bbar = (float*)take((size_t)NL * 32 * 64 * 16 * 2 * 4);
    p.ropeA = (float*)take((size_t)T * 64 * 2 * 4);
    p.ropeI = (float*)take((size_t)T * 32 * 2 * 4);
    p.win16 = (__half*)take((size_t)NPK * D * 2);
    p.wb16 = (__half*)take((size_t)3 * D * W * 2);
    p.wo16 = (__half*)take((size_t)D * D * 2);
    p.wglu16 = (__half*)take((size_t)W * W * 2);
    p.h16 = (__half*)take((size_t)T * D * 2);       p.merged16 = p.h16; p.stT16 = p.h16;
    p.q16 = (__half*)take(TW2);                     p.mp32 = (float*)p.q16;
    p.lf32 = (float*)take((size_t)T * W * 4);
    p.v16 = (__half*)take(TW2);
    p.hgg16 = (__half*)take(TW2);
    p.atq16 = (__half*)take(TW2);
    p.atk16 = (__half*)take((size_t)T * 128 * 2);
    p.atv16 = (__half*)take((size_t)T * 128 * 2);
    p.atg16 = (__half*)take(TW2);
    p.ixq16 = (__half*)take(TW2);
    p.ixk16 = (__half*)take((size_t)T * 64 * 2);
    p.ixw32 = (float*)take((size_t)T * 8 * 4);
    p.s5u16 = (__half*)take(TW2);
    p.s5g16 = (__half*)take(TW2);
    p.mg16 = (__half*)take((size_t)T * 3072 * 2);
    p.ys = (__half*)take(3 * TW2);
    p.ypre16 = (__half*)take(TW2);
    p.dbg = (unsigned*)take(256);
    p.xbar = (unsigned*)take((size_t)XCD_BAR_WORDS * 4);
    p.pw = (float*)take((size_t)NL * 32 * 64 * 65 * 2 * 4);
    p.sg = (float*)take((size_t)NL * 32 * 2 * 4);
    p.kmat16 = (__half*)take((size_t)32 * 64 * 256 * 2);
    p.hs16 = (__half*)take((size_t)32 * 128 * 1024 * 2);
    p.gs16 = (__half*)take((size_t)32 * 1024 * 128 * 2);
    p.e32 = (float*)take((size_t)32 * 8 * 32 * 128 * 4);
    p.x16 = (__half*)take((size_t)32 * 8 * 32 * 128 * 2);
    p.dec32 = (float*)take((size_t)1024 * 128 * 4);
    p.mask = (unsigned*)take((size_t)T * 64 * 4);
    p.kf16 = (__half*)take((size_t)T * 128 * 2);
    p.vf16 = (__half*)take((size_t)T * 128 * 2);
    p.ikf16 = (__half*)take((size_t)T * 64 * 2);
    if (off > ws_size) { fprintf(stderr, "workspace too small: need %zu have %zu\n", off, ws_size); return; }
    (void)hipMemsetAsync(p.xbar, 0, (size_t)XCD_BAR_WORDS * 4, stream);
    (void)hipMemsetAsync(p.mod, 0, (size_t)NL * NB * 3072 * 4, stream);
    void* args[] = {&p};
    hipError_t e = hipLaunchCooperativeKernel((void*)mega, dim3(grid_blocks), dim3(512), args, LDS_BYTES, stream);
    if (e != hipSuccess) fprintf(stderr, "cooperative launch failed: %s (grid %d)\n", hipGetErrorString(e), grid_blocks);
}
```

Baseline: 4.215 ms.

## Rework DSA attention, hg pass prefetch, 8-bit merge gates, and fast transcendentals

Replaces the per-wave dsa_attend with a block-level MFMA flash-style attention that stages the gathered K/V tiles in LDS, double-buffered, with a lazy max rescale. The hg passes now load their inputs (lf, v, q, state, gates) into registers before the barriers. Merge gates are stored as 8-bit quantized values instead of fp16, halving gate traffic but coarsening gate precision. Other changes: transcendentals use raw exp2/rcp/log builtins, the scan loops are restructured into grid-stride form, and dsa_select work is reordered for load balance.

```diff
diff --git a/kernel.hip b/kernel.hip
--- a/kernel.hip
+++ b/kernel.hip
@@ -27,13 +27,14 @@
 
 __device__ __forceinline__ float sigmoid_f(float v) { return 1.f / (1.f + expf(-v)); }
 __device__ __forceinline__ float silu_f(float v) { return v / (1.f + expf(-v)); }
-__device__ __forceinline__ float gelu_tanh_f(float v) { return 0.5f * v * (1.f + tanhf(0.7978845608028654f * (v + 0.044715f * v * v * v))); }
+__device__ __forceinline__ float gelu_tanh_f(float v) { const float u = 0.7978845608028654f * (v + 0.044715f * v * v * v); return v * __builtin_amdgcn_rcpf(1.f + __builtin_amdgcn_exp2f(-2.885390081777927f * u)); }
 __device__ __forceinline__ float wave_sum(float v) {
 #pragma unroll
     for (int o = 32; o > 0; o >>= 1) v += __shfl_xor(v, o);
     return v;
 }
 __device__ __forceinline__ void lds_fence() { asm volatile("s_waitcnt lgkmcnt(0)" ::: "memory"); }
+#define BAR_LDS() do { asm volatile("s_waitcnt lgkmcnt(0)" ::: "memory"); __builtin_amdgcn_s_barrier(); asm volatile("" ::: "memory"); } while (0)
 __device__ __forceinline__ int tidx() { int t = threadIdx.x; asm volatile("" : "+v"(t)); return t; }
 
 __device__ void phase0(const Params& p) {
@@ -49,7 +50,7 @@
             for (int k = 0; k < 128; ++k) {
                 const float wv = w[(size_t)k * 3072];
 #pragma unroll
-                for (int b = 0; b < NB; ++b) { const float cv = p.c[b * 1024 + ksl * 128 + k]; acc[b] += (cv / (1.f + __expf(-cv))) * wv; }
+                for (int b = 0; b < NB; ++b) { const float cv = p.c[b * 1024 + ksl * 128 + k]; acc[b] += cv * __builtin_amdgcn_rcpf(1.f + __builtin_amdgcn_exp2f(-1.4426950408889634f * cv)) * wv; }
             }
 #pragma unroll
             for (int b = 0; b < NB; ++b) atomicAdd(p.mod + ((size_t)l * NB + b) * 3072 + col, acc[b]);
@@ -262,8 +263,8 @@
 #undef PG_SCHED
 }
 }
-__device__ __forceinline__ float fsig(float v) { return 1.f / (1.f + __expf(-v)); }
-__device__ __forceinline__ float fsilu(float v) { return v / (1.f + __expf(-v)); }
+__device__ __forceinline__ float fsig(float v) { return __builtin_amdgcn_rcpf(1.f + __builtin_amdgcn_exp2f(-1.4426950408889634f * v)); }
+__device__ __forceinline__ float fsilu(float v) { return v * fsig(v); }
 __device__ __forceinline__ u32x4 pack8(const f32x4 a, const f32x4 b) {
     const h8 v = {(_Float16)a[0], (_Float16)a[1], (_Float16)a[2], (_Float16)a[3], (_Float16)b[0], (_Float16)b[1], (_Float16)b[2], (_Float16)b[3]};
     return __builtin_bit_cast(u32x4, v);
@@ -323,7 +324,7 @@
                     for (int m = 0; m < 4; ++m) {
                         f32x4 a = acc[ai][bj][m][0], b = acc[ai][bj][m][1];
 #pragma unroll
-                        for (int j = 0; j < 4; ++j) { a[j] = __logf(fmaxf(l0[j] + (1.f - l0[j]) * fsig(a[j]), 1e-30f)); b[j] = __logf(fmaxf(l1[j] + (1.f - l1[j]) * fsig(b[j]), 1e-30f)); }
+                        for (int j = 0; j < 4; ++j) { a[j] = 0.6931471805599453f * __builtin_amdgcn_logf(fmaxf(l0[j] + (1.f - l0[j]) * fsig(a[j]), 1e-30f)); b[j] = 0.6931471805599453f * __builtin_amdgcn_logf(fmaxf(l1[j] + (1.f - l1[j]) * fsig(b[j]), 1e-30f)); }
                         float* o = lf32 + (row0 + ai * 128 + m * 16) * W + cb + bj * 128;
                         *(f32x4*)o = a; *(f32x4*)(o + 4) = b;
                     }
@@ -353,14 +354,22 @@
         else {
             int lane = fq * 16 + fr;
             asm volatile("" : "+v"(lane));
-            __half* base = mg16 + ((((size_t)u.pm * 12 + (pn - 20)) * 8 + wr * 4 + wc) * 16) * 512 + lane * 8;
+            unsigned char* base = (unsigned char*)mg16 + ((((size_t)u.pm * 12 + (pn - 20)) * 8 + wr * 4 + wc) * 16) * 512 + lane * 8;
 #pragma unroll
             for (int ai = 0; ai < 2; ++ai)
 #pragma unroll
                 for (int m = 0; m < 4; ++m)
 #pragma unroll
-                    for (int bj = 0; bj < 2; ++bj)
-                        *(u32x4*)(base + ((ai * 4 + m) * 2 + bj) * 512) = pack8(actv<2>(acc[ai][bj][m][0]), actv<2>(acc[ai][bj][m][1]));
+                    for (int bj = 0; bj < 2; ++bj) {
+                        const f32x4 a = actv<2>(acc[ai][bj][m][0]), b = actv<2>(acc[ai][bj][m][1]);
+                        unsigned lo = 0, hi = 0;
+#pragma unroll
+                        for (int j = 0; j < 4; ++j) {
+                            lo |= (unsigned)max(1, (int)__builtin_rintf(a[j] * 255.f)) << (8 * j);
+                            hi |= (unsigned)max(1, (int)__builtin_rintf(b[j] * 255.f)) << (8 * j);
+                        }
+                        *(uint2*)(base + ((ai * 4 + m) * 2 + bj) * 512) = make_uint2(lo, hi);
+                    }
         }
     }
 };
@@ -390,7 +399,11 @@
 };
 struct EpiMerge {
     static constexpr bool PERM = true, KEEP_ACC = true;
-    const __half* mg16; __half* merged16;
+    const unsigned char* mg8; __half* merged16;
+    static __device__ __forceinline__ void dec8(const uint2 w, float (&g)[8]) {
+#pragma unroll
+        for (int j = 0; j < 4; ++j) { g[j] = (float)((w.x >> (8 * j)) & 255u); g[4 + j] = (float)((w.y >> (8 * j)) & 255u); }
+    }
     __device__ __forceinline__ void operator()(f32x4 (&acc)[2][2][4][2], const pg::Unit& u, int wr, int wc, int fr, int fq) const {
         const size_t row0 = (size_t)u.pm * 256 + wr * 64 + fr; const int c0 = u.pn * 256 + wc * 32 + 8 * fq, n = u.aux;
         int lofs = ((wr * 4 + wc) * 16) * 512 + (fq * 16 + fr) * 8;
@@ -403,18 +416,16 @@
                 for (int bj = 0; bj < 2; ++bj) {
                     const size_t r = row0 + ai * 128 + m * 16; const int col = c0 + bj * 128;
                     const size_t goff = (size_t)lofs + ((ai * 4 + m) * 2 + bj) * 512;
-                    float g[8]; unpack8(*(const u32x4*)(mg16 + ((size_t)u.pm * 12 + n * 4 + u.pn) * 16 * 8 * 512 + goff), g);
-#pragma unroll
-                    for (int j = 0; j < 8; ++j) g[j] = fmaxf(g[j], 1e-4f);
+                    float g[8]; dec8(*(const uint2*)(mg8 + ((size_t)u.pm * 12 + n * 4 + u.pn) * 16 * 8 * 512 + goff), g);
                     f32x4 a = acc[ai][bj][m][0], b = acc[ai][bj][m][1];
                     if (n < 2) {
-                        float gn[8]; unpack8(*(const u32x4*)(mg16 + ((size_t)u.pm * 12 + (n + 1) * 4 + u.pn) * 16 * 8 * 512 + goff), gn);
-#pragma unroll
-                        for (int j = 0; j < 4; ++j) { a[j] *= g[j] * __builtin_amdgcn_rcpf(fmaxf(gn[j], 1e-4f)); b[j] *= g[4 + j] * __builtin_amdgcn_rcpf(fmaxf(gn[4 + j], 1e-4f)); }
+                        float gn[8]; dec8(*(const uint2*)(mg8 + ((size_t)u.pm * 12 + (n + 1) * 4 + u.pn) * 16 * 8 * 512 + goff), gn);
+#pragma unroll
+                        for (int j = 0; j < 4; ++j) { a[j] *= g[j] * __builtin_amdgcn_rcpf(gn[j]); b[j] *= g[4 + j] * __builtin_amdgcn_rcpf(gn[4 + j]); }
                         acc[ai][bj][m][0] = a; acc[ai][bj][m][1] = b;
                     } else {
 #pragma unroll
-                        for (int j = 0; j < 4; ++j) { a[j] *= g[j]; b[j] *= g[4 + j]; }
+                        for (int j = 0; j < 4; ++j) { a[j] *= g[j] * (1.f / 255.f); b[j] *= g[4 + j] * (1.f / 255.f); }
                         *(u32x4*)(merged16 + r * D + col) = pack8(a, b);
                         acc[ai][bj][m][0] = (f32x4){0.f, 0.f, 0.f, 0.f}; acc[ai][bj][m][1] = (f32x4){0.f, 0.f, 0.f, 0.f};
                     }
@@ -681,48 +692,177 @@
         }
 }
 
+__device__ __forceinline__ void dsa_attend_block(const Params& p, int b, int jq, float* lds) {
+    const int tid = tidx(), w = tid >> 6, lane = tid & 63, half = lane >> 5, col = lane & 31;
+    const int grp = w & 3, hf = w >> 2, th = tid & 255;
+    const int q0 = 32 * jq + 8 * grp, qi = q0 + (col >> 2), hd = col & 3;
+    const int Tt = jq + 1, Th = (Tt + 1) >> 1;
+    const int t0 = hf ? Th : 0, nt = hf ? Tt - Th : Th;
+    __half* stg = (__half*)lds;
+    const __half* qp = p.atq16 + (size_t)(b * S + qi) * W + hd * 128 + 8 * half;
+    h8 qf[8];
+#pragma unroll
+    for (int ks = 0; ks < 8; ++ks) qf[ks] = *(const h8*)(qp + 16 * ks);
+    f32x16 o[4];
+#pragma unroll
+    for (int et = 0; et < 4; ++et)
+#pragma unroll
+        for (int r = 0; r < 16; ++r) o[et][r] = 0.f;
+    float m = -INFINITY, l = 0.f;
+    const unsigned* mrow = p.mask + (size_t)(b * S + qi) * 64;
+    const __half* kfb = p.kf16 + (size_t)b * 64 * 4096;
+    const __half* vfb = p.vf16 + (size_t)b * 64 * 4096;
+    h8 sr[4];
+    __syncthreads();
+    if (nt > 0) {
+        sr[0] = *(const h8*)(kfb + (size_t)t0 * 4096 + th * 8); sr[1] = *(const h8*)(kfb + (size_t)t0 * 4096 + (th + 256) * 8);
+        sr[2] = *(const h8*)(vfb + (size_t)t0 * 4096 + th * 8); sr[3] = *(const h8*)(vfb + (size_t)t0 * 4096 + (th + 256) * 8);
+        __half* d = stg + (size_t)hf * 8192;
+        *(h8*)(d + th * 8) = sr[0]; *(h8*)(d + (th + 256) * 8) = sr[1]; *(h8*)(d + 4096 + th * 8) = sr[2]; *(h8*)(d + 4096 + (th + 256) * 8) = sr[3];
+    }
+    unsigned mw = nt > 0 ? mrow[t0] : 0u;
+    __syncthreads();
+#pragma unroll 1
+    for (int r = 0; r < Th; ++r) {
+        const bool act = r < nt, nxt = r + 1 < nt;
+        unsigned mwn = 0u;
+        if (nxt) {
+            const size_t tn = (size_t)(t0 + r + 1) * 4096;
+            sr[0] = *(const h8*)(kfb + tn + th * 8); sr[1] = *(const h8*)(kfb + tn + (th + 256) * 8);
+            sr[2] = *(const h8*)(vfb + tn + th * 8); sr[3] = *(const h8*)(vfb + tn + (th + 256) * 8);
+            mwn = mrow[t0 + r + 1];
+        }
+        if (act) {
+            const __half* st = stg + (size_t)((r & 1) * 2 + hf) * 8192 + lane * 8;
+            const unsigned mws = mw >> (4 * half);
+            f32x16 s;
+#pragma unroll
+            for (int i = 0; i < 16; ++i) s[i] = 0.f;
+            h8 kf[8];
+#pragma unroll
+            for (int ks = 0; ks < 8; ++ks) kf[ks] = *(const h8*)(st + ks * 512);
+#pragma unroll
+            for (int ks = 0; ks < 8; ++ks) s = __builtin_amdgcn_mfma_f32_32x32x16_f16(kf[ks], qf[ks], s, 0, 0, 0);
+            h8 vf[8];
+#pragma unroll
+            for (int i = 0; i < 8; ++i) vf[i] = *(const h8*)(st + 4096 + i * 512);
+            float tmax = -INFINITY;
+#pragma unroll
+            for (int i = 0; i < 16; ++i) { s[i] = (mws & (1u << ((i & 3) + 8 * (i >> 2)))) ? s[i] : -INFINITY; tmax = fmaxf(tmax, s[i]); }
+            { const auto sw = __builtin_amdgcn_permlane32_swap(__float_as_uint(tmax), __float_as_uint(tmax), false, false); tmax = fmaxf(__uint_as_float(sw[0]), __uint_as_float(sw[1])); }
+            if (__any(tmax > m + 11.5f)) {
+                const float mn = fmaxf(m, tmax), msf = mn == -INFINITY ? 0.f : mn;
+                const float cs = __builtin_amdgcn_exp2f(m - msf);
+                l *= cs; m = mn;
+#pragma unroll
+                for (int et = 0; et < 4; ++et)
+#pragma unroll
+                    for (int i = 0; i < 16; ++i) o[et][i] *= cs;
+            }
+            const float ms2 = m == -INFINITY ? 0.f : m;
+            float ps = 0.f;
+#pragma unroll
+            for (int i = 0; i < 16; ++i) { s[i] = __builtin_amdgcn_exp2f(s[i] - ms2); ps += s[i]; }
+            l += ps;
+            h8 pb[2];
+#pragma unroll
+            for (int s2 = 0; s2 < 2; ++s2)
+#pragma unroll
+                for (int j = 0; j < 8; ++j) pb[s2][j] = (_Float16)s[8 * s2 + j];
+#pragma unroll
+            for (int et = 0; et < 4; ++et)
+#pragma unroll
+                for (int s2 = 0; s2 < 2; ++s2) o[et] = __builtin_amdgcn_mfma_f32_32x32x16_f16(vf[et * 2 + s2], pb[s2], o[et], 0, 0, 0);
+        }
+        if (nxt) {
+            __half* d = stg + (size_t)(((r + 1) & 1) * 2 + hf) * 8192;
+            *(h8*)(d + th * 8) = sr[0]; *(h8*)(d + (th + 256) * 8) = sr[1]; *(h8*)(d + 4096 + th * 8) = sr[2]; *(h8*)(d + 4096 + (th + 256) * 8) = sr[3];
+        }
+        mw = mwn;
+        __syncthreads();
+    }
+    l += __shfl_xor(l, 32);
+    float* mg = lds;
+    if (hf == 1) {
+        float* d = mg + (size_t)grp * 66 * 64 + lane;
+#pragma unroll
+        for (int et = 0; et < 4; ++et)
+#pragma unroll
+            for (int i = 0; i < 16; ++i) d[(et * 16 + i) * 64] = o[et][i];
+        d[64 * 64] = m; d[65 * 64] = l;
+    }
+    __syncthreads();
+    if (hf == 0) {
+        const float* d = mg + (size_t)grp * 66 * 64 + lane;
+        const float m2 = d[64 * 64], l2 = d[65 * 64];
+        const float mn = fmaxf(m, m2), msf = mn == -INFINITY ? 0.f : mn;
+        const float a1 = __builtin_amdgcn_exp2f(m - msf), a2 = __builtin_amdgcn_exp2f(m2 - msf);
+        const float inv = 1.f / (l * a1 + l2 * a2);
+        __half* yb = p.ys + (size_t)T * W + (size_t)(b * S + qi) * W + hd * 128;
+        const __half* gp = p.atg16 + (size_t)(b * S + qi) * W + hd * 128;
+#pragma unroll
+        for (int et = 0; et < 4; ++et)
+#pragma unroll
+            for (int r4 = 0; r4 < 4; ++r4) {
+                const int e0 = 32 * et + 8 * r4 + 4 * half;
+                const h4 gv = *(const h4*)(gp + e0);
+                h4 ov;
+#pragma unroll
+                for (int j = 0; j < 4; ++j) ov[j] = (_Float16)((o[et][4 * r4 + j] * a1 + d[(et * 16 + 4 * r4 + j) * 64] * a2) * inv * (float)gv[j]);
+                *(h4*)(yb + e0) = ov;
+            }
+    }
+    __syncthreads();
+}
+
 typedef __bf16 bf8 __attribute__((ext_vector_type(8)));
 constexpr int HG_QS = 136;
 constexpr int HG_VS = 72;
-__device__ __forceinline__ void hg_cumsum(const Params& p, int tok0, int hd, int tid, float* segt, float (&lf)[16], float (&bcs)[16], float& blast, float& bref) {
+struct HgIn { float lf[16]; h8 q0, q1, v0, v1; };
+__device__ __forceinline__ void hg_issue_loads(const Params& p, int tok0, int hd, int tid, bool need_q, HgIn& in) {
+    const int d = tid & 127, seg = tid >> 7;
+    const size_t base = (size_t)(tok0 + seg * 16) * W + hd * 128 + d;
+#pragma unroll
+    for (int i = 0; i < 16; ++i) in.lf[i] = p.lf32[base + (size_t)i * W];
+#pragma unroll
+    for (int i = 0; i < 8; ++i) { in.v0[i] = __builtin_bit_cast(_Float16, p.v16[base + (size_t)i * W]); in.v1[i] = __builtin_bit_cast(_Float16, p.v16[base + (size_t)(8 + i) * W]); }
+    if (need_q) {
+#pragma unroll
+        for (int i = 0; i < 8; ++i) { in.q0[i] = __builtin_bit_cast(_Float16, p.q16[base + (size_t)i * W]); in.q1[i] = __builtin_bit_cast(_Float16, p.q16[base + (size_t)(8 + i) * W]); }
+    }
+}
+__device__ __forceinline__ void hg_cumsum(int tid, float* segt, const float (&lf)[16], float (&bcs)[16], float& blast, float& bref) {
     const int d = tid & 127, seg = tid >> 7;
     float run = 0.f;
 #pragma unroll
-    for (int i = 0; i < 16; ++i) { lf[i] = p.lf32[(size_t)(tok0 + seg * 16 + i) * W + hd * 128 + d]; run += lf[i]; bcs[i] = run; }
+    for (int i = 0; i < 16; ++i) { run += lf[i]; bcs[i] = run; }
     segt[seg * 128 + d] = run;
-    __syncthreads();
+    BAR_LDS();
     const float s0 = segt[d], s1 = segt[128 + d], s2 = segt[256 + d], s3 = segt[384 + d];
     const float off = seg == 0 ? 0.f : (seg == 1 ? s0 : (seg == 2 ? s0 + s1 : s0 + s1 + s2));
 #pragma unroll
     for (int i = 0; i < 16; ++i) bcs[i] += off;
     blast = s0 + s1 + s2 + s3; bref = s0 + s1;
 }
-__device__ __forceinline__ void hg_load_vt(const Params& p, int tok0, int hd, int tid, __half* VT) {
-    const int e = tid & 127, seg = tid >> 7;
-    h8 v0, v1;
-#pragma unroll
-    for (int i = 0; i < 8; ++i) { v0[i] = __builtin_bit_cast(_Float16, p.v16[(size_t)(tok0 + seg * 16 + i) * W + hd * 128 + e]); v1[i] = __builtin_bit_cast(_Float16, p.v16[(size_t)(tok0 + seg * 16 + 8 + i) * W + hd * 128 + e]); }
-    *(h8*)(VT + e * HG_VS + seg * 16) = v0; *(h8*)(VT + e * HG_VS + seg * 16 + 8) = v1;
-}
-__device__ void hg_pass1(const Params& p, int u, float* lds) {
+__device__ __forceinline__ void hg_pass1(const Params& p, int u, float* lds, const HgIn& in) {
     const int tid = tidx(), w = tid >> 6, lane = tid & 63, half = lane >> 5, col = lane & 31;
     const int c = u & 31, bh = u >> 5, hd = bh & 3, b = bh >> 2, tok0 = b * S + c * 64;
     __half* KH = (__half*)lds;
     __half* VT = KH + 128 * HG_VS;
     float* segt = (float*)(VT + 128 * HG_VS);
-    __syncthreads();
-    float lf[16], bcs[16], blast, bref;
-    hg_cumsum(p, tok0, hd, tid, segt, lf, bcs, blast, bref);
+    BAR_LDS();
+    float bcs[16], blast, bref;
+    hg_cumsum(tid, segt, in.lf, bcs, blast, bref);
     {
         const int d = tid & 127, seg = tid >> 7;
         h8 k0, k1;
 #pragma unroll
-        for (int i = 0; i < 8; ++i) { k0[i] = (_Float16)((1.f - __expf(lf[i])) * __expf(blast - bcs[i])); k1[i] = (_Float16)((1.f - __expf(lf[8 + i])) * __expf(blast - bcs[8 + i])); }
+        for (int i = 0; i < 8; ++i) { k0[i] = (_Float16)((1.f - __expf(in.lf[i])) * __expf(blast - bcs[i])); k1[i] = (_Float16)((1.f - __expf(in.lf[8 + i])) * __expf(blast - bcs[8 + i])); }
         *(h8*)(KH + d * HG_VS + seg * 16) = k0; *(h8*)(KH + d * HG_VS + seg * 16 + 8) = k1;
         if (seg == 0) p.dec32[(size_t)u * 128 + d] = __expf(blast);
-    }
-    hg_load_vt(p, tok0, hd, tid, VT);
-    __syncthreads();
+        *(h8*)(VT + d * HG_VS + seg * 16) = in.v0; *(h8*)(VT + d * HG_VS + seg * 16 + 8) = in.v1;
+    }
+    BAR_LDS();
     const int dt = w >> 1;
     h8 af[4];
 #pragma unroll
@@ -741,8 +881,9 @@
     }
 }
 __device__ void hg_scan(const Params& p) {
-    const int gt = blockIdx.x * 512 + tidx();
-    if (gt >= 32 * 128 * 16) return;
+    const int t = tidx();
+    if (t >= 256) return;
+    for (int gt = blockIdx.x * 256 + t; gt < 32 * 128 * 16; gt += gridDim.x * 256) {
     const int d8 = (gt & 15) * 8, e = (gt >> 4) & 127, bh = gt >> 11;
     float s[8];
 #pragma unroll
@@ -750,17 +891,18 @@
     for (int c = 0; c < 32; ++c) {
         const size_t u = (size_t)bh * 32 + c;
         h8* ptr = (h8*)(p.stT16 + (u * 128 + e) * 128 + d8);
-        const h8 t = *ptr;
+        const h8 tv = *ptr;
         const f32x4 g0 = *(const f32x4*)(p.dec32 + u * 128 + d8), g1 = *(const f32x4*)(p.dec32 + u * 128 + d8 + 4);
         h8 o;
 #pragma unroll
         for (int j = 0; j < 8; ++j) o[j] = (_Float16)s[j];
         *ptr = o;
 #pragma unroll
-        for (int j = 0; j < 4; ++j) { s[j] = g0[j] * s[j] + (float)t[j]; s[4 + j] = g1[j] * s[4 + j] + (float)t[4 + j]; }
-    }
-}
-__device__ void hg_pass3(const Params& p, int l, int u, float* lds) {
+        for (int j = 0; j < 4; ++j) { s[j] = g0[j] * s[j] + (float)tv[j]; s[4 + j] = g1[j] * s[4 + j] + (float)tv[4 + j]; }
+    }
+    }
+}
+__device__ __forceinline__ void hg_pass3(const Params& p, int l, int u, float* lds, const HgIn& in) {
     const int tid = tidx(), w = tid >> 6, lane = tid & 63, half = lane >> 5, col = lane & 31;
     const int c = u & 31, bh = u >> 5, hd = bh & 3, b = bh >> 2, tok0 = b * S + c * 64;
     __half* QI = (__half*)lds;
@@ -769,23 +911,33 @@
     __half* VT = (__half*)(KM + 64 * HG_QS);
     float* segt = (float*)(VT + 128 * HG_VS);
     float* part = segt + 512;
-    __syncthreads();
-    float lf[16], bcs[16], blast, bref;
-    hg_cumsum(p, tok0, hd, tid, segt, lf, bcs, blast, bref);
+    const int tt = w & 1, et = w >> 1;
+    h8 sf[8];
+    {
+        const __half* sp = p.stT16 + ((size_t)u * 128 + et * 32 + col) * 128 + 8 * half;
+#pragma unroll
+        for (int ks = 0; ks < 8; ++ks) sf[ks] = *(const h8*)(sp + 16 * ks);
+    }
+    const size_t ob = (size_t)(tok0 + tt * 32 + col) * W + hd * 128;
+    h4 gv[4];
+#pragma unroll
+    for (int r4 = 0; r4 < 4; ++r4) gv[r4] = *(const h4*)(p.hgg16 + ob + et * 32 + 8 * r4 + 4 * half);
+    BAR_LDS();
+    float bcs[16], blast, bref;
+    hg_cumsum(tid, segt, in.lf, bcs, blast, bref);
     {
         const int d = tid & 127, seg = tid >> 7;
 #pragma unroll
         for (int i = 0; i < 16; ++i) {
             const int tk = seg * 16 + i;
-            const float q = __half2float(p.q16[(size_t)(tok0 + tk) * W + hd * 128 + d]);
+            const float q = (float)(i < 8 ? in.q0[i & 7] : in.q1[i & 7]);
             QI[tk * HG_QS + d] = __float2half(q * __expf(bcs[i]));
             QM[tk * HG_QS + d] = (__bf16)(q * __expf(bcs[i] - bref));
-            KM[tk * HG_QS + d] = (__bf16)((1.f - __expf(lf[i])) * __expf(bref - bcs[i]));
-        }
-    }
-    hg_load_vt(p, tok0, hd, tid, VT);
-    __syncthreads();
-    const int tt = w & 1, et = w >> 1;
+            KM[tk * HG_QS + d] = (__bf16)((1.f - __expf(in.lf[i])) * __expf(bref - bcs[i]));
+        }
+        *(h8*)(VT + d * HG_VS + seg * 16) = in.v0; *(h8*)(VT + d * HG_VS + seg * 16 + 8) = in.v1;
+    }
+    BAR_LDS();
     h8 pb[2][2];
     bf8 qm[8];
 #pragma unroll
@@ -825,29 +977,26 @@
         }
     }
     {
-        const __half* sp = p.stT16 + ((size_t)u * 128 + et * 32 + col) * 128 + 8 * half;
-#pragma unroll
-        for (int ks = 0; ks < 8; ++ks) o = __builtin_amdgcn_mfma_f32_32x32x16_f16(*(const h8*)(sp + 16 * ks), *(const h8*)(QI + (tt * 32 + col) * HG_QS + 16 * ks + 8 * half), o, 0, 0, 0);
+#pragma unroll
+        for (int ks = 0; ks < 8; ++ks) o = __builtin_amdgcn_mfma_f32_32x32x16_f16(sf[ks], *(const h8*)(QI + (tt * 32 + col) * HG_QS + 16 * ks + 8 * half), o, 0, 0, 0);
     }
     float ss = 0.f;
 #pragma unroll
     for (int r = 0; r < 16; ++r) ss += o[r] * o[r];
     ss += __shfl_xor(ss, 32);
     if (half == 0) part[et * 64 + tt * 32 + col] = ss;
-    __syncthreads();
+    BAR_LDS();
     const int tk = tt * 32 + col;
     const float tot = part[tk] + part[64 + tk] + part[128 + tk] + part[192 + tk];
     const float rs = rsqrtf(tot * (1.f / 128.f) + EPS);
     const float* on = p.onorm_g + l * 128;
-    const size_t ob = (size_t)(tok0 + tk) * W + hd * 128;
 #pragma unroll
     for (int r4 = 0; r4 < 4; ++r4) {
         const int e0 = et * 32 + 8 * r4 + 4 * half;
-        const h4 gv = *(const h4*)(p.hgg16 + ob + e0);
         const f32x4 nv = *(const f32x4*)(on + e0);
         h4 ov;
 #pragma unroll
-        for (int j = 0; j < 4; ++j) ov[j] = (_Float16)(o[4 * r4 + j] * rs * nv[j] * (float)gv[j]);
+        for (int j = 0; j < 4; ++j) ov[j] = (_Float16)(o[4 * r4 + j] * rs * nv[j] * (float)gv[r4][j]);
         *(h4*)(p.ys + ob + e0) = ov;
     }
 }
@@ -963,8 +1112,9 @@
     }
 }
 __device__ void s5_scan(const Params& p, int l) {
-    const int gt = blockIdx.x * 512 + tidx();
-    if (gt >= 32 * 8 * 64) return;
+    const int t = tidx();
+    if (t < 256 || t >= 320) return;
+    for (int gt = blockIdx.x * 64 + (t - 256); gt < 32 * 8 * 64; gt += gridDim.x * 64) {
     const int s = gt & 63, b = (gt >> 6) & 7, g = gt >> 9;
     const size_t lg = (size_t)l * 32 + g;
     const float ar = p.pw[((lg * 64 + s) * 65 + 64) * 2], ai = p.pw[((lg * 64 + s) * 65 + 64) * 2 + 1];
@@ -976,6 +1126,7 @@
         const float nr = ar * xr - ai * xi + er, ni = ar * xi + ai * xr + ei;
         xr = nr; xi = ni;
     }
+    }
 }
 __device__ void s5_pass3(const Params& p, int l, int g, int b, float* lds) {
     const int tid = tidx(), w = tid >> 6, lane = tid & 63, half = lane >> 5, col = lane & 31;
@@ -1032,24 +1183,43 @@
     const int c = blockIdx.x, G = gridDim.x;
     phase_fix(p, l, lds);
     for (int u = c; u < 256; u += G) s5_pass1(p, u >> 3, u & 7, lds);
-    for (int u = c; u < 1024; u += G) hg_pass1(p, u, lds);
+#pragma unroll 1
+    for (int u = c; u < 1024; u += G) {
+        HgIn cur; const int bh = u >> 5;
+        hg_issue_loads(p, (bh >> 2) * S + (u & 31) * 64, bh & 3, tidx(), false, cur);
+        hg_pass1(p, u, lds, cur);
+    }
+    __syncthreads();
 }
 __device__ void phase_mix2(const Params& p, int l, float* lds) {
     const int c = blockIdx.x, G = gridDim.x;
     s5_scan(p, l);
     hg_scan(p);
     __syncthreads();
-    for (int it = c; it < NB * 64; it += G) { const int b = it >> 6, jp = it & 63; dsa_select(p, b, jp * 16, lds); dsa_select(p, b, (127 - jp) * 16, lds); }
+    for (int cb = c; cb < 256; cb += G) {
+        const int b = cb >> 5, cc = cb & 31, k = cc & 15;
+#pragma unroll 1
+        for (int i = 0; i < 4; ++i) {
+            const int j = cc < 16 ? (i == 0 ? k : (i == 1 ? 80 + k : (i == 2 ? 111 - k : 112 + k)))
+                                  : (i == 0 ? 16 + k : (i == 1 ? 47 - k : (i == 2 ? 48 + k : 79 - k)));
+            dsa_select(p, b, j * 16, lds);
+        }
+    }
 }
 __device__ void phase_mix3(const Params& p, int l, float* lds) {
-    const int w = tidx() >> 6;
     for (int c = blockIdx.x; c < 256; c += gridDim.x) {
         const int b = c >> 5, cc = c & 31;
-        const int g = w < 4 ? cc * 4 + w : 255 - (cc * 4 + (w - 4));
-        dsa_attend(p, b, g);
+#pragma unroll 1
+        for (int k = 0; k < 2; ++k) dsa_attend_block(p, b, k ? 63 - cc : cc, lds);
     }
     for (int u = blockIdx.x; u < 256; u += gridDim.x) s5_pass3(p, l, u >> 3, u & 7, lds);
-    for (int u = blockIdx.x; u < 1024; u += gridDim.x) hg_pass3(p, l, u, lds);
+#pragma unroll 1
+    for (int u = blockIdx.x; u < 1024; u += gridDim.x) {
+        HgIn cur; const int bh = u >> 5;
+        hg_issue_loads(p, (bh >> 2) * S + (u & 31) * 64, bh & 3, tidx(), true, cur);
+        hg_pass3(p, l, u, lds, cur);
+    }
+    __syncthreads();
 }
 
 #define XB_TMO      128
@@ -1153,7 +1323,7 @@
         {
             PHASE_PARAMS();
             SchedMerge sc{(const char*)p.ys, (const char*)p.wb16, G, c};
-            EpiMerge ep{p.mg16, p.merged16};
+            EpiMerge ep{(const unsigned char*)p.mg16, p.merged16};
             pg::gemm_phase(ldsb, W, sc, ep);
         }
         xcd_barrier(xbar);
```

After: 3.894 ms. 7.6% less time.
